# Performance work log

Hardware: AMD Instinct MI355X
Metric: run time of the kernel (lower is better)

## Reference

```python
"""Two layers of a bidirectional hybrid encoder trunk with parallel head groups.

Each layer: pre-RMSNorm -> one combined input projection whose columns are
partitioned between (A) a Fourier token-mixing group (4 channel groups of 64)
and (B) a multi-head latent attention group (6 heads, low-rank q / kv latents,
decoupled shared rotary key, per-head QK RMSNorm, non-causal softmax over all
positions). Each group's output gets a branch RMSNorm, the two are concatenated
(256 + 768 = 1024) and mapped by one output projection into the residual.
Then pre-RMSNorm -> squared-ReLU MLP (hidden 4 * D_MODEL) -> residual.

Inputs: x (BATCH, SEQ, D_MODEL) float32, positions (BATCH, SEQ) int32,
per-layer parameters stacked on a leading DEPTH axis.
Output: (BATCH, SEQ, D_MODEL).
"""
import math
import jax, jax.numpy as jnp
from jax import lax

D_MODEL = 1024
BATCH = 16
SEQ = 2048
DEPTH = 2

F_GROUPS = 4
F_GROUP_DIM = 64
F_WIDTH = F_GROUPS * F_GROUP_DIM
N_HEADS = 6
Q_LORA = 256
KV_LORA = 256
QK_NOPE = 128
QK_ROPE = 64
V_DIM = 128
QK_DIM = QK_NOPE + QK_ROPE
A_WIDTH = N_HEADS * V_DIM
MIX_WIDTH = F_WIDTH + A_WIDTH
IN_WIDTH = F_WIDTH + Q_LORA + KV_LORA + QK_ROPE
ROPE_BASE = 10000.0
Q_BLOCK = 128
MAX_POS_OFFSET = 1024
D_FF = 4 * D_MODEL
EPS = 1e-6


def rms_norm(x, g):
    xf = x.astype(jnp.float32)
    y = xf * lax.rsqrt(jnp.mean(xf * xf, axis=-1, keepdims=True) + EPS)
    return (y * g.astype(jnp.float32)).astype(x.dtype)


def rotary_tables(positions):
    half = QK_ROPE // 2
    inv_freq = ROPE_BASE ** (-jnp.arange(half, dtype=jnp.float32) / half)
    ang = positions.astype(jnp.float32)[..., None] * inv_freq
    return jnp.cos(ang)[:, :, None, :], jnp.sin(ang)[:, :, None, :]


def apply_rotary(x, cos, sin):
    xf = x.astype(jnp.float32)
    x1, x2 = jnp.split(xf, 2, axis=-1)
    out = jnp.concatenate([x1 * cos - x2 * sin, x2 * cos + x1 * sin], axis=-1)
    return out.astype(x.dtype)


def fourier_mixer(u, w_fourier):
    b, s, _ = u.shape
    ug = u.reshape(b, s, F_GROUPS, F_GROUP_DIM).astype(jnp.float32)
    fr = jnp.real(jnp.fft.fft2(ug, axes=(1, 3), norm='ortho'))
    y = jnp.einsum('bsgc,gcd->bsgd', fr, w_fourier.astype(jnp.float32))
    return y.reshape(b, s, F_WIDTH).astype(u.dtype)


def dense_attention(q, k, v):
    b, s, h, dk = q.shape
    dv = v.shape[-1]
    nblk = s // Q_BLOCK
    scale = 1.0 / math.sqrt(dk)
    kf = jnp.transpose(k, (0, 2, 1, 3)).astype(jnp.float32)
    vf = jnp.transpose(v, (0, 2, 1, 3)).astype(jnp.float32)
    qb = jnp.transpose(q, (0, 2, 1, 3)).reshape(b, h, nblk, Q_BLOCK, dk)
    qb = jnp.transpose(qb, (2, 0, 1, 3, 4))

    def one_block(qblk):
        scores = jnp.einsum('bhqd,bhkd->bhqk', qblk.astype(jnp.float32), kf) * scale
        probs = jax.nn.softmax(scores, axis=-1)
        return jnp.einsum('bhqk,bhkd->bhqd', probs, vf)

    o = lax.map(one_block, qb)
    o = jnp.transpose(o, (1, 0, 3, 2, 4)).reshape(b, s, h, dv)
    return o.astype(q.dtype)


def mla_mixer(c_q, c_kv, k_pe, cos, sin, q_a_g, w_q_up, kv_a_g, w_kv_up, q_norm_g, k_norm_g):
    b, s, _ = c_q.shape
    q = (rms_norm(c_q, q_a_g) @ w_q_up).reshape(b, s, N_HEADS, QK_DIM)
    kv = (rms_norm(c_kv, kv_a_g) @ w_kv_up).reshape(b, s, N_HEADS, QK_NOPE + V_DIM)
    k_nope, v = kv[..., :QK_NOPE], kv[..., QK_NOPE:]
    k_pe_h = jnp.broadcast_to(k_pe[:, :, None, :], (b, s, N_HEADS, QK_ROPE))
    k = jnp.concatenate([k_nope, k_pe_h], axis=-1)
    q = rms_norm(q, q_norm_g)
    k = rms_norm(k, k_norm_g)
    q = jnp.concatenate([q[..., :QK_NOPE], apply_rotary(q[..., QK_NOPE:], cos, sin)], axis=-1)
    k = jnp.concatenate([k[..., :QK_NOPE], apply_rotary(k[..., QK_NOPE:], cos, sin)], axis=-1)
    o = dense_attention(q, k, v)
    return o.reshape(b, s, A_WIDTH)


def setup_inputs(seed: int = 0) -> dict:
    key = jax.random.key(seed)
    ks = jax.random.split(key, 18)
    f32 = jnp.float32

    def w(k, shape, fan_in):
        return jax.random.normal(k, shape, f32) * (fan_in ** -0.5)

    def gain(k, shape):
        return 1.0 + 0.05 * jax.random.normal(k, shape, f32)

    x = jax.random.normal(ks[0], (BATCH, SEQ, D_MODEL), f32)
    offsets = jax.random.randint(ks[1], (BATCH, 1), 0, MAX_POS_OFFSET, dtype=jnp.int32)
    positions = (jnp.arange(SEQ, dtype=jnp.int32)[None, :] + offsets).astype(jnp.int32)
    return {
        'x': x,
        'positions': positions,
        'attn_norm_g': gain(ks[2], (DEPTH, D_MODEL)),
        'w_in': w(ks[3], (DEPTH, D_MODEL, IN_WIDTH), D_MODEL),
        'w_fourier': w(ks[4], (DEPTH, F_GROUPS, F_GROUP_DIM, F_GROUP_DIM), F_GROUP_DIM),
        'q_a_g': gain(ks[5], (DEPTH, Q_LORA)),
        'w_q_up': w(ks[6], (DEPTH, Q_LORA, N_HEADS * QK_DIM), Q_LORA),
        'kv_a_g': gain(ks[7], (DEPTH, KV_LORA)),
        'w_kv_up': w(ks[8], (DEPTH, KV_LORA, N_HEADS * (QK_NOPE + V_DIM)), KV_LORA),
        'q_norm_g': gain(ks[9], (DEPTH, QK_DIM)),
        'k_norm_g': gain(ks[10], (DEPTH, QK_DIM)),
        'fourier_out_g': gain(ks[11], (DEPTH, F_WIDTH)),
        'attn_out_g': gain(ks[12], (DEPTH, A_WIDTH)),
        'w_out': w(ks[13], (DEPTH, MIX_WIDTH, D_MODEL), MIX_WIDTH),
        'mlp_norm_g': gain(ks[14], (DEPTH, D_MODEL)),
        'w_mlp_in': w(ks[15], (DEPTH, D_MODEL, D_FF), D_MODEL),
        'w_mlp_out': w(ks[16], (DEPTH, D_FF, D_MODEL), D_FF),
    }


def reference(x, positions, attn_norm_g, w_in, w_fourier, q_a_g, w_q_up, kv_a_g, w_kv_up,
              q_norm_g, k_norm_g, fourier_out_g, attn_out_g, w_out, mlp_norm_g,
              w_mlp_in, w_mlp_out):
    cos, sin = rotary_tables(positions)
    splits = [F_WIDTH, F_WIDTH + Q_LORA, F_WIDTH + Q_LORA + KV_LORA]
    for l in range(DEPTH):
        h = rms_norm(x, attn_norm_g[l])
        z = h @ w_in[l]
        z_f, c_q, c_kv, k_pe = jnp.split(z, splits, axis=-1)
        y_f = rms_norm(fourier_mixer(z_f, w_fourier[l]), fourier_out_g[l])
        y_a = rms_norm(mla_mixer(c_q, c_kv, k_pe, cos, sin, q_a_g[l], w_q_up[l], kv_a_g[l],
                                 w_kv_up[l], q_norm_g[l], k_norm_g[l]), attn_out_g[l])
        x = x + jnp.concatenate([y_f, y_a], axis=-1) @ w_out[l]
        hm = rms_norm(x, mlp_norm_g[l]) @ w_mlp_in[l]
        x = x + jnp.square(jax.nn.relu(hm)) @ w_mlp_out[l]
    return x
```

## Files before the change

kernel.hip:

```cpp
#include <hip/hip_runtime.h>
#include <cstdio>
#include <cstdint>

typedef unsigned short bf16_t;
typedef short bf16x8 __attribute__((ext_vector_type(8)));
typedef float f32x4 __attribute__((ext_vector_type(4)));
typedef unsigned u32x4 __attribute__((ext_vector_type(4)));
typedef unsigned u32x2 __attribute__((ext_vector_type(2)));
#define LAS __attribute__((address_space(3)))

constexpr int BATCH = 16, SEQ = 2048, DM = 1024, T = BATCH * SEQ, DEPTH = 2;
constexpr int FW = 256, QL = 256, KVL = 256, ROPE_D = 64, NOPE = 128, VD = 128, NH = 6, QKD = 192;
constexpr int INW = 832, INWP = 1024, QUPW = NH * QKD  , QUPWP = 1280, KVUPW = NH * 256  , AW = NH * VD  , FF = 4096;
constexpr float EPS = 1e-6f;
constexpr float QSCALE = 0.07216878364870322f * 1.4426950408889634f;
constexpr float DFT_NRM = 0.0027621358640099515f;

constexpr size_t MiB = 1u << 20;
constexpr size_t WS_CTL = 0;
constexpr size_t WS_W = 1 * MiB, LW = 22 * MiB;
constexpr size_t OW_IN = 0, OW_QUP = 2 * MiB, OW_KVUP = OW_QUP + 640 * 1024, OW_OUT = OW_KVUP + 768 * 1024, OW_MI = OW_OUT + 2 * MiB, OW_MO = OW_MI + 8 * MiB, OW_Y = OW_MO + 8 * MiB;
static_assert(OW_Y + 256 * 1024 <= LW, "layer weight block");
constexpr size_t WS_F = 45 * MiB;
constexpr size_t WS_SSQX = 61 * MiB;
constexpr size_t WS_SSQCQ = 63 * MiB, WS_SSQCKV = WS_SSQCQ + 512 * 1024;
constexpr size_t WS_XB = 64 * MiB;
constexpr size_t WS_MIX = 128 * MiB;
constexpr size_t WS_Q = 192 * MiB;
constexpr size_t WS_K = 264 * MiB;
constexpr size_t WS_V = 336 * MiB;
constexpr size_t WS_PQ = 384 * MiB;
constexpr size_t WS_UT = 416 * MiB;
constexpr size_t WS_H = 192 * MiB;
constexpr size_t WS_CQ = 448 * MiB, WS_CKV = 464 * MiB;
constexpr size_t WS_KPE = 480 * MiB;
constexpr size_t WS_ROPE = 484 * MiB;
constexpr size_t WS_SSQPE = 492 * MiB;
constexpr size_t WS_SSQA = WS_SSQPE + 256 * 1024;
constexpr size_t WS_RSTD = 494 * MiB;
constexpr size_t WS_END = 495 * MiB;
constexpr size_t WS_KRAW = 384 * MiB;
constexpr size_t WS_S = 384 * MiB;

__device__ __forceinline__ unsigned f2bf(float f) { unsigned u = __builtin_bit_cast(unsigned, f); return (u + 0x7fffu + ((u >> 16) & 1u)) >> 16; }
__device__ __forceinline__ unsigned pk2(float lo, float hi) { return f2bf(lo) | (f2bf(hi) << 16); }
__device__ __forceinline__ float bf2f(bf16_t h) { return __builtin_bit_cast(float, (unsigned)h << 16); }
__device__ __forceinline__ float add_xor32(float v) { auto rr = __builtin_amdgcn_permlane32_swap(__float_as_uint(v), __float_as_uint(v), false, false); return __uint_as_float(rr[0]) + __uint_as_float(rr[1]); }
__device__ __forceinline__ float add_xor16(float v) { return v + __uint_as_float(__builtin_amdgcn_ds_swizzle(__float_as_uint(v), 0x401F)); }
__device__ __forceinline__ float add_xor1(float v) { return v + __uint_as_float(__builtin_amdgcn_ds_swizzle(__float_as_uint(v), 0x041F)); }
__device__ __forceinline__ float wave_sum(float v) {
#pragma unroll
    for (int o = 1; o < 64; o <<= 1) v += __shfl_xor(v, o);
    return v;
}

struct Params {
    const float* x; const int* pos; const float* in[15];
    float* out; unsigned char* ws; int ph_lo, ph_hi, sub, pad;
};
enum { I_ANG = 0, I_WIN, I_WF, I_QAG, I_WQUP, I_KVAG, I_WKVUP, I_QNG, I_KNG, I_FOG, I_AOG, I_WOUT, I_MNG, I_WMI, I_WMO };

namespace pg8 {
#define PG8_LAS __attribute__((address_space(3)))
typedef unsigned short bf16_t;
typedef short bf16x8 __attribute__((ext_vector_type(8)));
typedef float f32x4 __attribute__((ext_vector_type(4)));
typedef unsigned u32x4 __attribute__((ext_vector_type(4)));
constexpr int BM = 256, BK = 64, HALF = 128, HTB = HALF * BK * 2  , STAGE_BYTES = 8 * HTB, NXCD = 8, WGM = 8;

__host__ __device__ __forceinline__ int lds_byte(int r, int c) { const int st = (r >> 4) * 2 + (c >> 5), rr = r & 15, cc = c & 31, ob = rr * 64 + cc * 2; return st * 1024 + (ob ^ (((ob >> 9) & 1) << 5)); }
__host__ __device__ __forceinline__ void stage_rc(int b, int& R, int& C) { const int st = b / 1024, sb = b % 1024, swz = sb ^ (((sb >> 9) & 1) << 5); R = (st >> 1) * 16 + swz / 64; C = (st & 1) * 32 + (swz % 64) / 2; }
__host__ __device__ __forceinline__ int perm32(int rho) { const int n = rho >> 4, i = rho & 15; return 8 * (i >> 2) + 4 * n + (i & 3); }

struct Unit { int pm, pn; };
struct Gemm { const bf16_t* A; const bf16_t* Bt; int M, N, K; };

struct StaticOrder {
    int nM, nN, nwg, G, c;
    __host__ __device__ void init(int M, int N, int G_, int c_) { nM = M / BM; nN = N / BM; nwg = nM * nN; G = G_; c = c_; }
    __host__ __device__ bool next(int i, Unit& u) const {
        const long L = (long)i * G + c; if (L >= nwg) return false;
        int wgid = (int)L; { const int q = nwg / NXCD, r = nwg % NXCD, xcd = wgid % NXCD, off = wgid / NXCD; wgid = (xcd < r ? xcd * (q + 1) : r * (q + 1) + (xcd - r) * q) + off; }
        const int nig = WGM * nN, gid = wgid / nig, fm = gid * WGM, gsz = (nM - fm) < WGM ? (nM - fm) : WGM;
        u.pm = fm + ((wgid % nig) % gsz); u.pn = (wgid % nig) / gsz; return true;
    }
    __device__ __forceinline__ void a_ready(const Unit&) const {}
    __device__ __forceinline__ void done(const Unit&) const {}
};

template <class Epi, class Sched, bool ALIGN_EPI = false, bool SP2 = false>
__device__ __forceinline__ void gemm_phase(PG8_LAS unsigned char* lds, const Gemm g, const Sched& S, const Epi& E, const int tid) {
    const int wid = __builtin_amdgcn_readfirstlane(tid >> 6), lane = tid & 63, wr = wid >> 2, wc = wid & 3, fr = lane & 15, fq = lane >> 4;
    int K_ = g.K; asm volatile("" : "+s"(K_));
    const int K = K_, nt = K / BK;
    unsigned voffA[2], voffB[2];
#pragma unroll
    for (int i = 0; i < 2; ++i) { int R, C; stage_rc(tid * 16 + i * 8192, R, C); const int Rb = Epi::PERM ? ((R & ~31) + perm32(R & 31)) : R;
        voffA[i] = (unsigned)(R * K + C) * 2u; voffB[i] = (unsigned)(Rb * K + C) * 2u; }
    const size_t kstep = (size_t)(BK * 2);
    const size_t hstep = (size_t)HALF * K * 2;
    const size_t tstep = 2 * hstep;
    const unsigned ldsw = (unsigned)wid * 1024u;
    const int aoff = lds_byte(wr * 64 + fr, fq * 8), boff = lds_byte(wc * 32 + fr, fq * 8);
#define PG8_SA(b, h) (((b) * 2 + (h)) * HTB)
#define PG8_SB(b, h) ((4 + (b) * 2 + (h)) * HTB)
#define PG8_STAGE(bufoff, gbase, voff) do { _Pragma("unroll") for (int _i = 0; _i < 2; ++_i) \
        __builtin_amdgcn_global_load_lds((const unsigned*)((const char*)(gbase) + (voff)[_i]), (PG8_LAS unsigned*)(lds + (bufoff) + ldsw + _i * 8192), 16, 0, 0); } while (0)
#define PG8_LDA(dst, b, h) do { _Pragma("unroll") for (int m = 0; m < 4; ++m) _Pragma("unroll") for (int k = 0; k < 2; ++k) dst[m][k] = *(const PG8_LAS bf16x8*)(lds + PG8_SA(b, h) + aoff + m * 2048 + k * 1024); } while (0)
#define PG8_LDB(dst, b, h) do { _Pragma("unroll") for (int n = 0; n < 2; ++n) _Pragma("unroll") for (int k = 0; k < 2; ++k) dst[n][k] = *(const PG8_LAS bf16x8*)(lds + PG8_SB(b, h) + boff + n * 2048 + k * 1024); } while (0)
#define PG8_MMA(ai, bj, At, Bt) do { __builtin_amdgcn_s_setprio(1); _Pragma("unroll") for (int m = 0; m < 4; ++m) _Pragma("unroll") for (int n = 0; n < 2; ++n) _Pragma("unroll") for (int k = 0; k < 2; ++k) \
        acc[ai][bj][m][n] = __builtin_amdgcn_mfma_f32_16x16x32_bf16(Bt[n][k], At[m][k], acc[ai][bj][m][n], 0, 0, 0); __builtin_amdgcn_s_setprio(0); } while (0)
#define PG8_WAIT_V(n) asm volatile("s_waitcnt vmcnt(" #n ")" ::: "memory")
#define PG8_WAIT_L(n) asm volatile("s_waitcnt lgkmcnt(" #n ")" ::: "memory")
#define PG8_BAR __builtin_amdgcn_s_barrier()
#define PG8_SCHED __builtin_amdgcn_sched_barrier(0)
    Unit cur, nxt; int ui = 0;
    if (!S.next(0, cur)) return;
    f32x4 acc[2][2][4][2];
#pragma unroll
    for (int a = 0; a < 2; ++a)
#pragma unroll
        for (int b = 0; b < 2; ++b)
#pragma unroll
            for (int m = 0; m < 4; ++m)
#pragma unroll
                for (int n = 0; n < 2; ++n) acc[a][b][m][n] = (f32x4){0.f, 0.f, 0.f, 0.f};
    bf16x8 At[4][2], B0[2][2], B1[2][2];
    const char* cA = (const char*)g.A + (size_t)cur.pm * tstep; const char* cB = (const char*)g.Bt + (size_t)cur.pn * tstep;
    S.a_ready(cur);
    if constexpr (SP2) {
        PG8_STAGE(PG8_SB(0, 0), cB, voffB); PG8_STAGE(PG8_SB(0, 1), cB + hstep, voffB); PG8_STAGE(PG8_SA(0, 0), cA, voffA); PG8_STAGE(PG8_SA(0, 1), cA + hstep, voffA);
        if (wr == 1) PG8_BAR;
        PG8_WAIT_V(2); PG8_BAR;
        PG8_STAGE(PG8_SB(1, 0), cB + kstep, voffB); PG8_STAGE(PG8_SA(1, 0), cA + kstep, voffA); PG8_STAGE(PG8_SB(1, 1), cB + hstep + kstep, voffB);
        PG8_WAIT_V(6); PG8_BAR;
    } else {
        PG8_STAGE(PG8_SB(0, 0), cB, voffB); PG8_STAGE(PG8_SA(0, 0), cA, voffA); PG8_STAGE(PG8_SB(0, 1), cB + hstep, voffB); PG8_STAGE(PG8_SA(0, 1), cA + hstep, voffA);
        if (wr == 1) PG8_BAR;
        PG8_WAIT_V(4); PG8_BAR;
        PG8_STAGE(PG8_SB(1, 0), cB + kstep, voffB); PG8_STAGE(PG8_SA(1, 0), cA + kstep, voffA); PG8_STAGE(PG8_SB(1, 1), cB + hstep + kstep, voffB);
        PG8_WAIT_V(6); PG8_BAR;
    }
    for (;;) {
        const bool has_next = S.next(ui + 1, nxt);
        const char* nA = has_next ? (const char*)g.A + (size_t)nxt.pm * tstep : cA; const char* nB = has_next ? (const char*)g.Bt + (size_t)nxt.pn * tstep : cB;
        for (int t = 0; t < nt; t += 2) {
            const bool last = (t == nt - 2);
            const char* a1 = cA + (size_t)(t + 1) * kstep;
            const char* a2 = last ? nA : cA + (size_t)(t + 2) * kstep; const char* b2 = last ? nB : cB + (size_t)(t + 2) * kstep;
            const char* a3 = a2 + kstep; const char* b3 = b2 + kstep;
            if (last && has_next) S.a_ready(nxt);
            if constexpr (SP2) {
            PG8_LDB(B0, 0, 0); PG8_LDB(B1, 0, 1); PG8_SCHED; PG8_LDA(At, 0, 0); PG8_STAGE(PG8_SA(1, 1), a1 + hstep, voffA);
            PG8_WAIT_V(8); PG8_WAIT_L(0); PG8_BAR; PG8_MMA(0, 0, At, B0); PG8_MMA(0, 1, At, B1); PG8_BAR; PG8_SCHED;
            PG8_LDA(At, 0, 1); PG8_STAGE(PG8_SB(0, 0), b2, voffB); PG8_STAGE(PG8_SB(0, 1), b2 + hstep, voffB); PG8_STAGE(PG8_SA(0, 0), a2, voffA);
            PG8_WAIT_V(8); PG8_WAIT_L(0); PG8_BAR; PG8_MMA(1, 0, At, B0); PG8_MMA(1, 1, At, B1); PG8_BAR; PG8_SCHED;
            PG8_LDB(B0, 1, 0); PG8_LDB(B1, 1, 1); PG8_SCHED; PG8_LDA(At, 1, 0); PG8_STAGE(PG8_SA(0, 1), a2 + hstep, voffA);
            PG8_WAIT_V(8); PG8_WAIT_L(0); PG8_BAR; PG8_MMA(0, 0, At, B0); PG8_MMA(0, 1, At, B1); PG8_BAR; PG8_SCHED;
            PG8_LDA(At, 1, 1); PG8_STAGE(PG8_SB(1, 0), b3, voffB); PG8_STAGE(PG8_SB(1, 1), b3 + hstep, voffB); PG8_STAGE(PG8_SA(1, 0), a3, voffA);
            PG8_WAIT_V(8); PG8_WAIT_L(0); PG8_BAR; PG8_MMA(1, 0, At, B0); PG8_MMA(1, 1, At, B1); PG8_BAR; PG8_SCHED;
            } else {
            PG8_LDB(B0, 0, 0); PG8_SCHED; PG8_LDA(At, 0, 0); PG8_STAGE(PG8_SA(1, 1), a1 + hstep, voffA);
            PG8_WAIT_L(8); PG8_BAR; PG8_WAIT_L(0); PG8_MMA(0, 0, At, B0); PG8_BAR; PG8_SCHED;
            PG8_LDB(B1, 0, 1); PG8_STAGE(PG8_SB(0, 0), b2, voffB);
            PG8_BAR; PG8_WAIT_L(0); PG8_MMA(0, 1, At, B1); PG8_BAR;
            PG8_LDA(At, 0, 1); PG8_STAGE(PG8_SA(0, 0), a2, voffA);
            PG8_BAR; PG8_WAIT_L(0); PG8_MMA(1, 0, At, B0); PG8_BAR; PG8_SCHED;
            PG8_STAGE(PG8_SB(0, 1), b2 + hstep, voffB);
            PG8_WAIT_V(6); PG8_BAR; PG8_MMA(1, 1, At, B1); PG8_BAR;
            PG8_LDB(B0, 1, 0); PG8_SCHED; PG8_LDA(At, 1, 0); PG8_STAGE(PG8_SA(0, 1), a2 + hstep, voffA);
            PG8_WAIT_L(8); PG8_BAR; PG8_WAIT_L(0); PG8_MMA(0, 0, At, B0); PG8_BAR; PG8_SCHED;
            PG8_LDB(B1, 1, 1); PG8_STAGE(PG8_SB(1, 0), b3, voffB);
            PG8_BAR; PG8_WAIT_L(0); PG8_MMA(0, 1, At, B1); PG8_BAR;
            PG8_LDA(At, 1, 1); PG8_STAGE(PG8_SA(1, 0), a3, voffA);
            PG8_BAR; PG8_WAIT_L(0); PG8_MMA(1, 0, At, B0); PG8_BAR; PG8_SCHED;
            PG8_STAGE(PG8_SB(1, 1), b3 + hstep, voffB);
            PG8_WAIT_V(6); PG8_BAR; PG8_MMA(1, 1, At, B1); PG8_BAR;
            }
            if constexpr (Epi::MIDK > 0) { if (t + 2 == Epi::MIDK) E.midk(acc, cur, wr, fr); }
        }
        if constexpr (ALIGN_EPI) { if (wr == 0) PG8_BAR; }
        if constexpr (!Epi::AFTER_DRAIN) { E(acc, cur, wr, wc, fr, fq); S.done(cur); }
        if (!has_next) break;
#pragma unroll
        for (int a = 0; a < 2; ++a)
#pragma unroll
            for (int b = 0; b < 2; ++b)
#pragma unroll
                for (int m = 0; m < 4; ++m)
#pragma unroll
                    for (int n = 0; n < 2; ++n) acc[a][b][m][n] = (f32x4){0.f, 0.f, 0.f, 0.f};
        cur = nxt; cA = nA; cB = nB; ++ui;
        if constexpr (ALIGN_EPI) { if (wr == 1) PG8_BAR; }
    }
    PG8_WAIT_V(0);
    if constexpr (!ALIGN_EPI) { if (wr == 0) PG8_BAR; }
    PG8_BAR;
    if constexpr (Epi::AFTER_DRAIN) { E.fused(acc, cur, wr, wc, fr, fq, lds, wid, lane); S.done(cur); }
#undef PG8_SA
#undef PG8_SB
#undef PG8_STAGE
#undef PG8_LDA
#undef PG8_LDB
#undef PG8_MMA
#undef PG8_WAIT_V
#undef PG8_WAIT_L
#undef PG8_BAR
#undef PG8_SCHED
}
}

namespace pg8 {
__device__ __forceinline__ unsigned cvt_pk_bf16(float lo, float hi) { unsigned r; asm volatile("v_cvt_pk_bf16_f32 %0, %1, %2" : "=v"(r) : "v"(lo), "v"(hi)); return r; }
__device__ __forceinline__ u32x4 pack8(const f32x4 a, const f32x4 b) { u32x4 w; w.x = cvt_pk_bf16(a[0], a[1]); w.y = cvt_pk_bf16(a[2], a[3]); w.z = cvt_pk_bf16(b[0], b[1]); w.w = cvt_pk_bf16(b[2], b[3]); return w; }
__device__ __forceinline__ float sum4(const f32x4 a) { return (a[0] + a[1]) + (a[2] + a[3]); }
__device__ __forceinline__ float ssq4(const f32x4 a) { return (a[0] * a[0] + a[1] * a[1]) + (a[2] * a[2] + a[3] * a[3]); }
__device__ __forceinline__ float rstd16(const float* p, float invn) { const f32x4* q = (const f32x4*)p; const f32x4 a = q[0], b = q[1], c = q[2], d = q[3]; return rsqrtf(((sum4(a) + sum4(b)) + (sum4(c) + sum4(d))) * invn + 1e-6f); }
__device__ __forceinline__ float rstd4(const float* p, float invn) { const f32x4 a = *(const f32x4*)p; return rsqrtf(sum4(a) * invn + 1e-6f); }
__device__ __forceinline__ float fq_sum(float s) { return add_xor32(add_xor16(s)); }

#define PG8_EPI_BAR() do { asm volatile("s_waitcnt lgkmcnt(0)" ::: "memory"); __builtin_amdgcn_s_barrier(); asm volatile("" ::: "memory"); } while (0)
typedef float f32x2 __attribute__((ext_vector_type(2)));
typedef unsigned u32x2 __attribute__((ext_vector_type(2)));
__device__ __forceinline__ void rstd8(float (&rs)[2][4], const float* part, int row0, float invn) {
    f32x4 t[2][4];
#pragma unroll
    for (int ai = 0; ai < 2; ++ai)
#pragma unroll
        for (int m = 0; m < 4; ++m) t[ai][m] = *(const f32x4*)(part + (size_t)(row0 + ai * HALF + m * 16) * 4);
#pragma unroll
    for (int ai = 0; ai < 2; ++ai)
#pragma unroll
        for (int m = 0; m < 4; ++m) rs[ai][m] = rsqrtf(sum4(t[ai][m]) * invn + 1e-6f);
}
struct EpiMlpIn { static constexpr bool PERM = true, AFTER_DRAIN = false; static constexpr int MIDK = 0;
    const float* ssqx; bf16_t* H;
    __device__ __forceinline__ void operator()(const f32x4 (&acc)[2][2][4][2], const Unit& u, int wr, int wc, int fr, int fq) const {
        const int row0 = u.pm * BM + wr * 64 + fr, col0 = u.pn * BM + wc * 32 + 8 * fq;
        float rs[2][4]; rstd8(rs, ssqx, row0, 1.f / 1024.f);
#pragma unroll
        for (int ai = 0; ai < 2; ++ai)
#pragma unroll
            for (int m = 0; m < 4; ++m) { bf16_t* rowp = H + (size_t)(row0 + ai * HALF + m * 16) * 4096 + col0;
#pragma unroll
                for (int bj = 0; bj < 2; ++bj) { f32x4 v0 = acc[ai][bj][m][0] * rs[ai][m], v1 = acc[ai][bj][m][1] * rs[ai][m];
#pragma unroll
                    for (int i = 0; i < 4; ++i) { const float a = fmaxf(v0[i], 0.f), b = fmaxf(v1[i], 0.f); v0[i] = a * a; v1[i] = b * b; }
                    *(u32x4*)(rowp + bj * HALF) = pack8(v0, v1); } }
    }
};
template <int MIDK_> struct EpiRes { static constexpr bool PERM = true, AFTER_DRAIN = false; static constexpr int MIDK = MIDK_;
    const float* xf; float* outf; bf16_t* XB; float* ssqx; const float* ssqa; PG8_LAS float* xch;
    __device__ __forceinline__ void midk(f32x4 (&acc)[2][2][4][2], const Unit& u, int wr, int fr) const {
#pragma unroll
        for (int ai = 0; ai < 2; ++ai)
#pragma unroll
            for (int mp = 0; mp < 2; ++mp) { f32x4 a[2], b[2];
#pragma unroll
                for (int k = 0; k < 2; ++k) { const float* q = ssqa + (size_t)(u.pm * BM + ai * HALF + wr * 64 + (2 * mp + k) * 16 + fr) * 8; a[k] = *(const f32x4*)q; b[k] = *(const f32x4*)(q + 4); }
#pragma unroll
                for (int k = 0; k < 2; ++k) { const float rs = rsqrtf((sum4(a[k]) + (b[k][0] + b[k][1])) * (1.f / 768.f) + 1e-6f);
#pragma unroll
                    for (int bj = 0; bj < 2; ++bj)
#pragma unroll
                        for (int n = 0; n < 2; ++n) acc[ai][bj][2 * mp + k][n] *= rs; }
                asm volatile("" ::: "memory"); }
    }
    __device__ __forceinline__ void operator()(const f32x4 (&acc)[2][2][4][2], const Unit& u, int wr, int wc, int fr, int fq) const {
        const int row0 = u.pm * BM + wr * 64 + fr, col0 = u.pn * BM + wc * 32 + 8 * fq;
        PG8_LAS float* xw = xch + (wr * 64 + fr) * 4 + wc; asm volatile("" : "+v"(xw));
#pragma unroll
        for (int ai = 0; ai < 2; ++ai) { f32x4 pre[4][2][2];
            if (xf) {
#pragma unroll
                for (int m = 0; m < 4; ++m)
#pragma unroll
                    for (int bj = 0; bj < 2; ++bj) { const float* q = xf + (size_t)(row0 + ai * HALF + m * 16) * 1024 + col0 + bj * HALF; pre[m][bj][0] = *(const f32x4*)q; pre[m][bj][1] = *(const f32x4*)(q + 4); }
            } else { u32x4 pb[4][2];
#pragma unroll
                for (int m = 0; m < 4; ++m)
#pragma unroll
                    for (int bj = 0; bj < 2; ++bj) pb[m][bj] = *(const u32x4*)(XB + (size_t)(row0 + ai * HALF + m * 16) * 1024 + col0 + bj * HALF);
#pragma unroll
                for (int m = 0; m < 4; ++m)
#pragma unroll
                    for (int bj = 0; bj < 2; ++bj) { const u32x4 w = pb[m][bj];
                        pre[m][bj][0] = (f32x4){__builtin_bit_cast(float, w.x << 16), __builtin_bit_cast(float, w.x & 0xffff0000u), __builtin_bit_cast(float, w.y << 16), __builtin_bit_cast(float, w.y & 0xffff0000u)};
                        pre[m][bj][1] = (f32x4){__builtin_bit_cast(float, w.z << 16), __builtin_bit_cast(float, w.z & 0xffff0000u), __builtin_bit_cast(float, w.w << 16), __builtin_bit_cast(float, w.w & 0xffff0000u)}; }
            }
#pragma unroll
            for (int m = 0; m < 4; ++m) { float s = 0.f;
#pragma unroll
                for (int bj = 0; bj < 2; ++bj) { const size_t off = (size_t)(row0 + ai * HALF + m * 16) * 1024 + col0 + bj * HALF;
                    const f32x4 o0 = pre[m][bj][0] + acc[ai][bj][m][0], o1 = pre[m][bj][1] + acc[ai][bj][m][1];
                    if (outf) { *(f32x4*)(outf + off) = o0; *(f32x4*)(outf + off + 4) = o1; }
                    else { *(u32x4*)(XB + off) = pack8(o0, o1); s += ssq4(o0) + ssq4(o1); } }
                if (!outf) { s = fq_sum(s); if (fq == 0) xw[(ai * HALF + m * 16) * 4] = s; } }
            asm volatile("" ::: "memory"); }
        if (!outf) {
            PG8_EPI_BAR();
            const int t = (wr * 4 + wc) * 64 + fq * 16 + fr;
            if (t < 256) { const f32x4 pz = *(const PG8_LAS f32x4*)(xch + t * 4); ssqx[(size_t)(u.pm * BM + t) * 4 + u.pn] = sum4(pz); }
        }
    }
};
struct EpiIn { static constexpr bool PERM = true, AFTER_DRAIN = false; static constexpr int MIDK = 0;
    const float* ssqx; bf16_t *UT, *CQ, *CKV, *KPER; float *ssqcq, *ssqckv, *ssqpe; const float *gk, *rope;
    __device__ __forceinline__ void operator()(const f32x4 (&acc)[2][2][4][2], const Unit& u, int wr, int wc, int fr, int fq) const {
        const int row0 = u.pm * BM + wr * 64 + fr, c0 = wc * 32 + 8 * fq, pn = u.pn;
        float rs8[2][4]; rstd8(rs8, ssqx, row0, 1.f / 1024.f);
#pragma unroll
        for (int ai = 0; ai < 2; ++ai)
#pragma unroll
            for (int m = 0; m < 4; ++m) { const int row = row0 + ai * HALF + m * 16; const float rs = rs8[ai][m];
                if (pn == 0) { const int b = row >> 11, s = row & 2047; bf16_t* base = UT + ((size_t)(b * 256 + c0)) * 2048 + s;
#pragma unroll
                    for (int bj = 0; bj < 2; ++bj)
#pragma unroll
                        for (int n = 0; n < 2; ++n)
#pragma unroll
                            for (int i = 0; i < 4; ++i) base[(size_t)(bj * HALF + 4 * n + i) * 2048] = (bf16_t)(cvt_pk_bf16(acc[ai][bj][m][n][i] * rs, 0.f) & 0xffffu);
                } else if (pn < 3) { bf16_t* dst = (pn == 1 ? CQ : CKV) + (size_t)row * 256 + c0; float s = 0.f;
#pragma unroll
                    for (int bj = 0; bj < 2; ++bj) { const f32x4 v0 = acc[ai][bj][m][0] * rs, v1 = acc[ai][bj][m][1] * rs; *(u32x4*)(dst + bj * HALF) = pack8(v0, v1); s += ssq4(v0) + ssq4(v1); }
                    s = fq_sum(s); if (fq == 0) (pn == 1 ? ssqcq : ssqckv)[(size_t)row * 4 + wc] = s;
                } else if (wc < 2) { const int j = 16 * wc + 4 * fq; const f32x4 v0 = acc[ai][0][m][0] * rs, v1 = acc[ai][0][m][1] * rs;
                    const f32x4 x1 = v0 * *(const f32x4*)(gk + 128 + j), x2 = v1 * *(const f32x4*)(gk + 160 + j);
                    const f32x4 cs = *(const f32x4*)(rope + (size_t)row * 64 + j), sn = *(const f32x4*)(rope + (size_t)row * 64 + 32 + j);
                    const f32x4 o1 = x1 * cs - x2 * sn, o2 = x2 * cs + x1 * sn;
                    *(u32x2*)(KPER + (size_t)row * 64 + j) = (u32x2){cvt_pk_bf16(o1[0], o1[1]), cvt_pk_bf16(o1[2], o1[3])};
                    *(u32x2*)(KPER + (size_t)row * 64 + 32 + j) = (u32x2){cvt_pk_bf16(o2[0], o2[1]), cvt_pk_bf16(o2[2], o2[3])};
                    float s = fq_sum(ssq4(v0) + ssq4(v1)); if (fq == 0) ssqpe[(size_t)row * 2 + wc] = s; } }
    }
};
struct EpiDft { static constexpr bool PERM = true, AFTER_DRAIN = false; static constexpr int MIDK = 0;
    bf16_t* PQ;
    __device__ __forceinline__ void operator()(const f32x4 (&acc)[2][2][4][2], const Unit& u, int wr, int wc, int fr, int fq) const {
        const int pq = u.pm >> 3, sp0 = (u.pm & 7) * 256 + wr * 64 + fr, b = u.pn;
#pragma unroll
        for (int ai = 0; ai < 2; ++ai)
#pragma unroll
            for (int m = 0; m < 4; ++m) { bf16_t* rowp = PQ + ((size_t)(b * 2048 + sp0 + ai * HALF + m * 16)) * 512 + pq * 256 + wc * 32 + 8 * fq;
#pragma unroll
                for (int bj = 0; bj < 2; ++bj) *(u32x4*)(rowp + bj * HALF) = pack8(acc[ai][bj][m][0], acc[ai][bj][m][1]); }
    }
};
struct EpiQ { static constexpr bool PERM = true, AFTER_DRAIN = false; static constexpr int MIDK = 0;
    const float* ssqcq; bf16_t* Q;
    __device__ __forceinline__ void operator()(const f32x4 (&acc)[2][2][4][2], const Unit& u, int wr, int wc, int fr, int fq) const {
        const int row0 = u.pm * BM + wr * 64 + fr, col0 = u.pn * BM + wc * 32 + 8 * fq;
        float rs[2][4]; rstd8(rs, ssqcq, row0, 1.f / 256.f);
#pragma unroll
        for (int ai = 0; ai < 2; ++ai)
#pragma unroll
            for (int m = 0; m < 4; ++m) { bf16_t* rowp = Q + (size_t)(row0 + ai * HALF + m * 16) * 1152 + col0;
#pragma unroll
                for (int bj = 0; bj < 2; ++bj) if (col0 + bj * HALF < 1152) *(u32x4*)(rowp + bj * HALF) = pack8(acc[ai][bj][m][0] * rs[ai][m], acc[ai][bj][m][1] * rs[ai][m]); }
    }
};
struct EpiKV { static constexpr bool PERM = true, AFTER_DRAIN = false; static constexpr int MIDK = 0;
    const float *ssqckv, *ssqpe, *gk; const bf16_t* KPER; bf16_t *K, *V; PG8_LAS float* xch;
    __device__ __forceinline__ void operator()(const f32x4 (&acc)[2][2][4][2], const Unit& u, int wr, int wc, int fr, int fq) const {
        const int h = u.pn, row0 = u.pm * BM + wr * 64 + fr, c0 = wc * 32 + 8 * fq, j4 = 4 * (4 * wc + fq);
        float rck[2][4]; rstd8(rck, ssqckv, row0, 1.f / 256.f);
        PG8_LAS float* xw = xch + (wr * 64 + fr) * 4 + wc; asm volatile("" : "+v"(xw));
        f32x2 pe2[2][4]; u32x2 kp[2][4];
#pragma unroll
        for (int ai = 0; ai < 2; ++ai)
#pragma unroll
            for (int m = 0; m < 4; ++m) { const int row = row0 + ai * HALF + m * 16; pe2[ai][m] = *(const f32x2*)(ssqpe + (size_t)row * 2); kp[ai][m] = *(const u32x2*)(KPER + (size_t)row * 64 + j4);
                const f32x4 v0 = acc[ai][0][m][0] * rck[ai][m], v1 = acc[ai][0][m][1] * rck[ai][m]; const float s = fq_sum(ssq4(v0) + ssq4(v1));
                if (fq == 0) xw[(ai * HALF + m * 16) * 4] = s; }
        const f32x4 g0 = *(const f32x4*)(gk + c0), g1 = *(const f32x4*)(gk + c0 + 4);
        PG8_EPI_BAR();
        const PG8_LAS float* xr = xw - wc;
#pragma unroll
        for (int ai = 0; ai < 2; ++ai)
#pragma unroll
            for (int m = 0; m < 4; ++m) { const int row = row0 + ai * HALF + m * 16;
                const f32x4 part = *(const PG8_LAS f32x4*)(xr + (ai * HALF + m * 16) * 4);
                const float rc = rck[ai][m], rk = rsqrtf((sum4(part) + (pe2[ai][m][0] + pe2[ai][m][1])) * (1.f / 192.f) + 1e-6f), rr = rc * rk;
                *(u32x4*)(K + (size_t)row * 1152 + h * 192 + c0) = pack8(acc[ai][0][m][0] * rr * g0, acc[ai][0][m][1] * rr * g1);
                *(u32x4*)(V + (size_t)row * 768 + h * 128 + c0) = pack8(acc[ai][1][m][0] * rc, acc[ai][1][m][1] * rc);
                const unsigned a = kp[ai][m][0], b = kp[ai][m][1];
                *(u32x2*)(K + (size_t)row * 1152 + h * 192 + 128 + j4) = (u32x2){cvt_pk_bf16(__builtin_bit_cast(float, a << 16) * rk, __builtin_bit_cast(float, a & 0xffff0000u) * rk),
                                                                               cvt_pk_bf16(__builtin_bit_cast(float, b << 16) * rk, __builtin_bit_cast(float, b & 0xffff0000u) * rk)}; }
    }
};
struct EpiY { static constexpr bool PERM = true, AFTER_DRAIN = false; static constexpr int MIDK = 0;
    bf16_t* MIX; PG8_LAS float* xch;
    __device__ __forceinline__ void operator()(const f32x4 (&acc)[2][2][4][2], const Unit& u, int wr, int wc, int fr, int fq) const {
        const int row0 = u.pm * BM + wr * 64 + fr, c0 = wc * 32 + 8 * fq;
        PG8_LAS float* xw = xch + (wr * 64 + fr) * 4 + wc; asm volatile("" : "+v"(xw));
#pragma unroll
        for (int ai = 0; ai < 2; ++ai)
#pragma unroll
            for (int m = 0; m < 4; ++m) { float s = 0.f;
#pragma unroll
                for (int bj = 0; bj < 2; ++bj) s += ssq4(acc[ai][bj][m][0]) + ssq4(acc[ai][bj][m][1]);
                s = fq_sum(s); if (fq == 0) xw[(ai * HALF + m * 16) * 4] = s; }
        PG8_EPI_BAR();
        const PG8_LAS float* xr = xw - wc;
#pragma unroll
        for (int ai = 0; ai < 2; ++ai)
#pragma unroll
            for (int m = 0; m < 4; ++m) { const int row = row0 + ai * HALF + m * 16;
                const f32x4 part = *(const PG8_LAS f32x4*)(xr + (ai * HALF + m * 16) * 4); const float rf = rsqrtf(sum4(part) * (1.f / 256.f) + 1e-6f);
                bf16_t* rowp = MIX + (size_t)row * 1024 + 768 + c0;
#pragma unroll
                for (int bj = 0; bj < 2; ++bj) *(u32x4*)(rowp + bj * HALF) = pack8(acc[ai][bj][m][0] * rf, acc[ai][bj][m][1] * rf); }
    }
};
}

namespace att {
using f32x16 = __attribute__((ext_vector_type(16))) float;
using s16x4 = __attribute__((ext_vector_type(4))) short;
constexpr int NW = 8, QBLK = 32, KVBLK = 64, LDQ = 1152, LDK = 1152, LDV = 768;
constexpr int SHM_V = KVBLK * 128 * 2, SHM_K = KVBLK * 192 * 2;
constexpr int OFF_V = 0, OFF_K = 2 * SHM_V, OFF_WS = OFF_K + 2 * SHM_K, ATT_LDS = OFF_WS + NW * 64 * 4;
constexpr float THR = 8.f;
__device__ __forceinline__ int k_st(int key, int cc) { const int d0 = cc >> 1, hh = cc & 1; return d0 * 2048 + ((key * 32 + ((hh ^ ((key >> 3) & 1)) * 16)) ^ ((d0 & 1) * 64)); }
#define SBAR() __builtin_amdgcn_sched_barrier(0)
__device__ __forceinline__ int crow(int r, int hi) { return (r & 3) + 8 * (r >> 2) + 4 * hi; }
__device__ __forceinline__ unsigned cvtpk(float lo, float hi) { unsigned r; asm volatile("v_cvt_pk_bf16_f32 %0, %1, %2" : "=v"(r) : "v"(lo), "v"(hi)); return r; }

__device__ __forceinline__ void partialSM(f32x16& p0, f32x16& p1, float& m_reg, float& mn, float& alpha) {
  float pmax = p0[0];
#pragma unroll
  for (int r = 1; r < 16; ++r) pmax = fmaxf(pmax, p0[r]);
#pragma unroll
  for (int r = 0; r < 16; ++r) pmax = fmaxf(pmax, p1[r]);
  { auto rr = __builtin_amdgcn_permlane32_swap(__float_as_uint(pmax), __float_as_uint(pmax), false, false);
    pmax = fmaxf(__uint_as_float(rr[0]), __uint_as_float(rr[1])); }
  if (__builtin_expect(__all(pmax - m_reg <= THR), 1)) { mn = m_reg; alpha = 1.f; }
  else { mn = fmaxf(m_reg, pmax); alpha = __builtin_amdgcn_exp2f(m_reg - mn); m_reg = mn; }
#pragma unroll
  for (int r = 0; r < 16; ++r) p0[r] = p0[r] - mn;
#pragma unroll
  for (int r = 0; r < 16; ++r) p1[r] = p1[r] - mn;
#pragma unroll
  for (int r = 0; r < 16; ++r) p0[r] = __builtin_amdgcn_exp2f(p0[r]);
}
__device__ __forceinline__ void finishSM(f32x16& p0, f32x16& p1, float alpha, float& l_reg, bf16x8& pa0, bf16x8& pa1, bf16x8& pa2, bf16x8& pa3) {
#pragma unroll
  for (int r = 0; r < 16; ++r) p1[r] = __builtin_amdgcn_exp2f(p1[r]);
  float ps = 0;
#pragma unroll
  for (int r = 0; r < 16; ++r) ps += p0[r];
#pragma unroll
  for (int r = 0; r < 16; ++r) ps += p1[r];
  { auto rr = __builtin_amdgcn_permlane32_swap(__float_as_uint(ps), __float_as_uint(ps), false, false);
    ps = __uint_as_float(rr[0]) + __uint_as_float(rr[1]); }
  l_reg = l_reg * alpha + ps;
#define PK4(P, BASE, OUT) do { unsigned a0 = cvtpk(P[BASE + 0], P[BASE + 1]), a1 = cvtpk(P[BASE + 2], P[BASE + 3]);   \
    unsigned b0 = cvtpk(P[BASE + 4], P[BASE + 5]), b1 = cvtpk(P[BASE + 6], P[BASE + 7]);                              \
    auto r0 = __builtin_amdgcn_permlane32_swap(a0, b0, false, false); auto r1 = __builtin_amdgcn_permlane32_swap(a1, b1, false, false); \
    u32x4 w = {r0[0], r1[0], r0[1], r1[1]}; OUT = *reinterpret_cast<bf16x8*>(&w); } while (0)
  PK4(p0, 0, pa0); PK4(p0, 8, pa1); PK4(p1, 0, pa2); PK4(p1, 8, pa3);
#undef PK4
}
__device__ __forceinline__ void qkt(f32x16& p0, f32x16& p1, const LAS char* Ks, const bf16x8* qr, int kb) {
  p0 = f32x16{}; p1 = f32x16{};
  const LAS char* ke = Ks + kb; const LAS char* ko = Ks + (kb ^ 64);
#pragma unroll
  for (int d0 = 0; d0 < 12; ++d0) { const LAS char* a = (d0 & 1) ? ko : ke;
    const bf16x8 b0 = *(const LAS bf16x8*)(a + d0 * 2048);
    const bf16x8 b1 = *(const LAS bf16x8*)(a + d0 * 2048 + 1024);
    p0 = __builtin_amdgcn_mfma_f32_32x32x16_bf16(b0, qr[d0], p0, 0, 0, 0);
    p1 = __builtin_amdgcn_mfma_f32_32x32x16_bf16(b1, qr[d0], p1, 0, 0, 0); }
}
__device__ __forceinline__ int v_st(int k, int c) { const int kk = (k & ~0xC) | ((k & 4) << 1) | ((k & 8) >> 1); return ((kk >> 3) * 4 + (c >> 5)) * 512 + ((kk & 7) * 32 + (c & 31)) * 2; }
__device__ __forceinline__ int v_rd_base(int lane) { return ((lane & 3) << 3) | (((lane >> 2) & 3) << 6) | (((lane >> 4) & 1) << 5) | (((lane >> 5) & 1) << 8); }
constexpr int v_rd_off(int d0, int ks, int half) { return d0 * 512 + ks * 4096 + half * 2048; }
template <int OFF> __device__ __forceinline__ s16x4 tr_read(int vb) {
  s16x4 r; asm volatile("ds_read_b64_tr_b16 %0, %1 offset:%2" : "=&v"(r) : "v"(vb), "i"(OFF) : "memory"); return r;
}
template <int D0> __device__ __forceinline__ void pv_one(f32x16& od, int vb, bf16x8 pa0, bf16x8 pa1, bf16x8 pa2, bf16x8 pa3) {
  const s16x4 l0 = tr_read<v_rd_off(D0, 0, 0)>(vb), h0 = tr_read<v_rd_off(D0, 0, 1)>(vb), l1 = tr_read<v_rd_off(D0, 1, 0)>(vb), h1 = tr_read<v_rd_off(D0, 1, 1)>(vb);
  const s16x4 l2 = tr_read<v_rd_off(D0, 2, 0)>(vb), h2 = tr_read<v_rd_off(D0, 2, 1)>(vb), l3 = tr_read<v_rd_off(D0, 3, 0)>(vb), h3 = tr_read<v_rd_off(D0, 3, 1)>(vb);
  asm volatile("s_waitcnt lgkmcnt(0)" ::: "memory"); SBAR();
#define PK(L, H) (bf16x8){L[0], L[1], L[2], L[3], H[0], H[1], H[2], H[3]}
  od = __builtin_amdgcn_mfma_f32_32x32x16_bf16(pa0, PK(l0, h0), od, 0, 0, 0);
  od = __builtin_amdgcn_mfma_f32_32x32x16_bf16(pa1, PK(l1, h1), od, 0, 0, 0);
  od = __builtin_amdgcn_mfma_f32_32x32x16_bf16(pa2, PK(l2, h2), od, 0, 0, 0);
  od = __builtin_amdgcn_mfma_f32_32x32x16_bf16(pa3, PK(l3, h3), od, 0, 0, 0);
#undef PK
}
__device__ __forceinline__ void pv_d0(f32x16* o, int vb, bf16x8 pa0, bf16x8 pa1, bf16x8 pa2, bf16x8 pa3) {
  pv_one<0>(o[0], vb, pa0, pa1, pa2, pa3); pv_one<1>(o[1], vb, pa0, pa1, pa2, pa3); pv_one<2>(o[2], vb, pa0, pa1, pa2, pa3); pv_one<3>(o[3], vb, pa0, pa1, pa2, pa3);
}

__device__ __forceinline__ void attn_unit(const bf16_t* __restrict__ Qb, const bf16_t* __restrict__ Kh, const bf16_t* __restrict__ Vh, bf16_t* __restrict__ Ob, float* __restrict__ ssq,
                                          const float* __restrict__ gq, const float* __restrict__ rope, LAS char* lds, const int tid) {
  const int wid = tid >> 6, lane = tid & 63, r32 = lane & 31, hi = lane >> 5;
  LAS char* V_lds = lds + OFF_V; LAS char* K_lds = lds + OFF_K;
  LAS float* wsf = (LAS float*)(lds + OFF_WS) + wid * 64; LAS float* li_l = wsf; LAS float* al_l = wsf + 32;
  float m_reg = -1e30f, l_reg = 0; f32x16 o[4] = {}; bf16x8 qr[12];
  {
    const bf16_t* Qw = Qb + (long)(wid * QBLK + r32) * LDQ + hi * 8;
    bf16x8 raw[12]; float ss = 0.f;
#pragma unroll
    for (int d0 = 0; d0 < 12; ++d0) raw[d0] = *reinterpret_cast<const bf16x8*>(Qw + d0 * 16);
#pragma unroll
    for (int d0 = 0; d0 < 12; ++d0)
#pragma unroll
      for (int j = 0; j < 8; ++j) { const float v = bf2f((bf16_t)raw[d0][j]); ss += v * v; }
    ss = add_xor32(ss);
    const float rq = rsqrtf(ss * (1.f / 192.f) + EPS) * QSCALE;
    const float* rp = rope + (long)(wid * QBLK + r32) * 64 + hi * 8;
#pragma unroll
    for (int d0 = 0; d0 < 8; ++d0) { const f32x4 g0 = *(const f32x4*)(gq + d0 * 16 + hi * 8), g1 = *(const f32x4*)(gq + d0 * 16 + hi * 8 + 4); float v[8];
#pragma unroll
      for (int j = 0; j < 8; ++j) v[j] = bf2f((bf16_t)raw[d0][j]) * rq * (j < 4 ? g0[j] : g1[j - 4]);
      u32x4 w = {cvtpk(v[0], v[1]), cvtpk(v[2], v[3]), cvtpk(v[4], v[5]), cvtpk(v[6], v[7])}; qr[d0] = *reinterpret_cast<bf16x8*>(&w);
      if (d0 & 1) asm volatile("" ::: "memory"); }
#pragma unroll
    for (int dd = 0; dd < 2; ++dd) {
      const f32x4 ga0 = *(const f32x4*)(gq + 128 + dd * 16 + hi * 8), ga1 = *(const f32x4*)(gq + 128 + dd * 16 + hi * 8 + 4);
      const f32x4 gb0 = *(const f32x4*)(gq + 160 + dd * 16 + hi * 8), gb1 = *(const f32x4*)(gq + 160 + dd * 16 + hi * 8 + 4);
      const f32x4 c0 = *(const f32x4*)(rp + dd * 16), c1 = *(const f32x4*)(rp + dd * 16 + 4), s0 = *(const f32x4*)(rp + 32 + dd * 16), s1 = *(const f32x4*)(rp + 32 + dd * 16 + 4);
      float o1[8], o2[8];
#pragma unroll
      for (int j = 0; j < 8; ++j) { const float x1 = bf2f((bf16_t)raw[8 + dd][j]) * rq * (j < 4 ? ga0[j] : ga1[j - 4]), x2 = bf2f((bf16_t)raw[10 + dd][j]) * rq * (j < 4 ? gb0[j] : gb1[j - 4]);
        const float c = j < 4 ? c0[j] : c1[j - 4], s = j < 4 ? s0[j] : s1[j - 4]; o1[j] = x1 * c - x2 * s; o2[j] = x2 * c + x1 * s; }
      u32x4 w1 = {cvtpk(o1[0], o1[1]), cvtpk(o1[2], o1[3]), cvtpk(o1[4], o1[5]), cvtpk(o1[6], o1[7])}; qr[8 + dd] = *reinterpret_cast<bf16x8*>(&w1);
      u32x4 w2 = {cvtpk(o2[0], o2[1]), cvtpk(o2[2], o2[3]), cvtpk(o2[4], o2[5]), cvtpk(o2[6], o2[7])}; qr[10 + dd] = *reinterpret_cast<bf16x8*>(&w2);
      asm volatile("" ::: "memory");
    }
  }
  int t1 = tid; asm volatile("" : "+v"(t1));
  const int sr = t1 >> 4, sc = (t1 & 15) * 8, vst0 = v_st(sr, sc), vst1 = v_st(32 + sr, sc);
  int kgo[3], kst[3];
#pragma unroll
  for (int i = 0; i < 3; ++i) { const int c = t1 + 512 * i, rest = c >> 3, key2 = rest / 6, cch = rest - key2 * 6, key = key2 * 2 + ((c >> 2) & 1), cc = cch * 4 + (c & 3); kgo[i] = key * LDK + cc * 8; kst[i] = k_st(key, cc); }
  const int kb = (t1 & 31) * 32 + ((((t1 >> 5) & 1) ^ ((t1 >> 3) & 1)) * 16);
  const int vb0 = (int)(unsigned)(size_t)V_lds + v_rd_base(t1 & 63);
  bf16x8 sv0, sv1, sk0, sk1, sk2;
#define SLOAD(k0) do { sv0 = *reinterpret_cast<const bf16x8*>(&Vh[(long)((k0) + sr) * LDV + sc]); sv1 = *reinterpret_cast<const bf16x8*>(&Vh[(long)((k0) + 32 + sr) * LDV + sc]); \
    sk0 = *reinterpret_cast<const bf16x8*>(&Kh[(long)(k0) * LDK + kgo[0]]); sk1 = *reinterpret_cast<const bf16x8*>(&Kh[(long)(k0) * LDK + kgo[1]]); sk2 = *reinterpret_cast<const bf16x8*>(&Kh[(long)(k0) * LDK + kgo[2]]); } while (0)
#define SWRITE(b) do { *(LAS bf16x8*)(V_lds + (b) * SHM_V + vst0) = sv0; *(LAS bf16x8*)(V_lds + (b) * SHM_V + vst1) = sv1; \
    *(LAS bf16x8*)(K_lds + (b) * SHM_K + kst[0]) = sk0; *(LAS bf16x8*)(K_lds + (b) * SHM_K + kst[1]) = sk1; *(LAS bf16x8*)(K_lds + (b) * SHM_K + kst[2]) = sk2; } while (0)
#define SWAIT() asm volatile("s_waitcnt vmcnt(0)" ::: "memory")
#define RESC(a) do { if (__any((a) < 1.f)) { if (hi == 0) al_l[r32] = (a); asm volatile("s_waitcnt lgkmcnt(0)" ::: "memory"); \
    _Pragma("unroll") for (int d = 0; d < 4; ++d) _Pragma("unroll") for (int r = 0; r < 16; ++r) o[d][r] *= al_l[crow(r, hi)]; } } while (0)
  f32x16 pA0, pA1, pB0, pB1; float mnA, mnB, alA, alB; bf16x8 pa0, pa1, pa2, pa3; constexpr int NT = SEQ / KVBLK;
  SLOAD(0); SWAIT(); SWRITE(0); __syncthreads();
  qkt(pA0, pA1, K_lds, qr, kb); partialSM(pA0, pA1, m_reg, mnA, alA);
  SLOAD(KVBLK); SWAIT(); SWRITE(1); __syncthreads();
  for (int j = 1; j + 1 < NT; j += 2) {
    SBAR(); qkt(pB0, pB1, K_lds + SHM_K, qr, kb);
    finishSM(pA0, pA1, alA, l_reg, pa0, pa1, pa2, pa3); SBAR();
    SLOAD((j + 1) * KVBLK); SBAR();
    pv_d0(o, vb0, pa0, pa1, pa2, pa3); partialSM(pB0, pB1, m_reg, mnB, alB);
    __syncthreads(); SWAIT(); SWRITE(0);
    RESC(alB); __syncthreads();
    SBAR(); qkt(pA0, pA1, K_lds, qr, kb);
    finishSM(pB0, pB1, alB, l_reg, pa0, pa1, pa2, pa3); SBAR();
    SLOAD((j + 2) * KVBLK); SBAR();
    pv_d0(o, vb0 + SHM_V, pa0, pa1, pa2, pa3); partialSM(pA0, pA1, m_reg, mnA, alA);
    __syncthreads(); SWAIT(); SWRITE(1);
    RESC(alA); __syncthreads();
  }
  SBAR(); qkt(pB0, pB1, K_lds + SHM_K, qr, kb);
  finishSM(pA0, pA1, alA, l_reg, pa0, pa1, pa2, pa3); SBAR();
  pv_d0(o, vb0, pa0, pa1, pa2, pa3); partialSM(pB0, pB1, m_reg, mnB, alB);
  __syncthreads(); RESC(alB);
  finishSM(pB0, pB1, alB, l_reg, pa0, pa1, pa2, pa3); SBAR();
  pv_d0(o, vb0 + SHM_V, pa0, pa1, pa2, pa3);
  if (hi == 0) li_l[r32] = l_reg;
  __syncthreads();
  { int t2 = tid; asm volatile("" : "+v"(t2));
  const int wid = t2 >> 6, lane = t2 & 63, r32 = lane & 31, hi = lane >> 5;
  LAS float* li_l = (LAS float*)(lds + OFF_WS) + wid * 64;
  LAS bf16_t* stg = (LAS bf16_t*)(lds + wid * 8192);
#pragma unroll
  for (int r = 0; r < 16; ++r) { const int orow = crow(r, hi); const float rl = __builtin_amdgcn_rcpf(li_l[orow]);
#pragma unroll
    for (int d0 = 0; d0 < 4; ++d0) stg[orow * 128 + d0 * 32 + r32] = (bf16_t)(cvtpk(o[d0][r] * rl, 0.f) & 0xffffu); }
  asm volatile("s_waitcnt lgkmcnt(0)" ::: "memory");
  { const int row = lane >> 1, half = lane & 1; const LAS u32x4* src = (const LAS u32x4*)(stg + row * 128 + half * 64); float s = 0.f;
    bf16_t* orow = Ob + (long)(wid * QBLK + row) * 1024 + half * 64;
#pragma unroll
    for (int i = 0; i < 8; ++i) { const u32x4 v = src[i]; *(u32x4*)(orow + i * 8) = v;
#pragma unroll
      for (int e = 0; e < 4; ++e) { const float a = __builtin_bit_cast(float, v[e] << 16), b = __builtin_bit_cast(float, v[e] & 0xffff0000u); s += a * a + b * b; } }
    s = add_xor1(s);
    if (half == 0) ssq[(long)(wid * QBLK + row) * 8] = s; }
  }
  __syncthreads();
#undef SLOAD
#undef SWRITE
#undef SWAIT
#undef RESC
}
#undef SBAR
}

constexpr int NWAVES = 8, MK_THREADS = NWAVES * 64;
constexpr int MK_LDS = 147456, XCH_OFF = 131072, MISC_OFF = XCH_OFF + 4096, CW_BAR = 4096, CTL_ZERO_BYTES = 65536;

__device__ __forceinline__ void tr_item(const float* W, int K, int N, int koff, const float* g1, const float* g2, int ksplit, bf16_t* WT, LAS float* scr, int item, int lane, int perm_from = 1 << 30) {
    const int nblk = N / 32, kb = item / nblk, nb = item % nblk, k0 = 64 * kb, n0 = 32 * nb;
#pragma unroll 8
    for (int i = 0; i < 32; ++i) {
        const int kk = 2 * i + (lane >> 5), kp = k0 + kk, ks = (kp + koff) & (K - 1);
        const float g = g1 ? (kp < ksplit ? g1[kp] : g2[kp - ksplit]) : 1.f;
        int nc = n0 + (lane & 31); if (nc >= perm_from) { const int c = nc - perm_from; nc = perm_from + ((c >> 2) & 1) * 32 + 16 * (c >> 5) + 4 * ((c >> 3) & 3) + (c & 3); }
        scr[kk * 33 + (lane & 31)] = W[(size_t)ks * N + nc] * g;
    }
    asm volatile("s_waitcnt lgkmcnt(0)" ::: "memory");
    const int c = lane & 7;
#pragma unroll
    for (int j = 0; j < 4; ++j) {
        const int n = (lane >> 3) + 8 * j; const LAS float* s = scr + (8 * c) * 33 + n;
        u32x4 o; o.x = pk2(s[0 * 33], s[1 * 33]); o.y = pk2(s[2 * 33], s[3 * 33]); o.z = pk2(s[4 * 33], s[5 * 33]); o.w = pk2(s[6 * 33], s[7 * 33]);
        *(u32x4*)(WT + (size_t)(n0 + n) * K + k0 + 8 * c) = o;
    }
    asm volatile("s_waitcnt lgkmcnt(0)" ::: "memory");
}

__device__ __forceinline__ void phase_prologue(const Params& p, LAS unsigned char* lds, const int tid) {
    const int lane = tid & 63, wave = tid >> 6;
    const int G = gridDim.x, gw = blockIdx.x * NWAVES + wave, NGW = G * NWAVES;
    const int gt = blockIdx.x * MK_THREADS + tid, NGT = G * MK_THREADS;
    LAS float* tab = (LAS float*)lds;
    LAS float* scr = (LAS float*)(lds + 8192 + wave * 8704);
    for (int j = tid; j < 2048; j += MK_THREADS) tab[j] = cospif((float)j * (1.0f / 1024.0f));
    __syncthreads();
    unsigned char* ws = p.ws;
    {
        constexpr int I_IN = 16 * 26, I_QU = 4 * 36, I_KV = 4 * 48, I_OUT = 16 * 32, I_MI = 16 * 128, I_MO = 64 * 32, I_L = I_IN + I_QU + I_KV + I_OUT + I_MI + I_MO;
        for (int it = gw; it < DEPTH * I_L; it += NGW) {
            const int l = it / I_L; int r = it % I_L; unsigned char* wl = ws + WS_W + (size_t)l * LW;
            if (r < I_IN) { tr_item(p.in[I_WIN] + (size_t)l * DM * INW, DM, INW, 0, p.in[I_ANG] + l * DM, nullptr, DM, (bf16_t*)(wl + OW_IN), scr, r, lane, 768); continue; } r -= I_IN;
            if (r < I_QU) { tr_item(p.in[I_WQUP] + (size_t)l * QL * QUPW, QL, QUPW, 0, p.in[I_QAG] + l * QL, nullptr, QL, (bf16_t*)(wl + OW_QUP), scr, r, lane); continue; } r -= I_QU;
            if (r < I_KV) { tr_item(p.in[I_WKVUP] + (size_t)l * KVL * KVUPW, KVL, KVUPW, 0, p.in[I_KVAG] + l * KVL, nullptr, KVL, (bf16_t*)(wl + OW_KVUP), scr, r, lane); continue; } r -= I_KV;
            if (r < I_OUT) { tr_item(p.in[I_WOUT] + (size_t)l * DM * DM, DM, DM, FW, p.in[I_AOG] + l * AW, p.in[I_FOG] + l * FW, AW, (bf16_t*)(wl + OW_OUT), scr, r, lane); continue; } r -= I_OUT;
            if (r < I_MI) { tr_item(p.in[I_WMI] + (size_t)l * DM * FF, DM, FF, 0, p.in[I_MNG] + l * DM, nullptr, DM, (bf16_t*)(wl + OW_MI), scr, r, lane); continue; } r -= I_MI;
            tr_item(p.in[I_WMO] + (size_t)l * FF * DM, FF, DM, 0, nullptr, nullptr, FF, (bf16_t*)(wl + OW_MO), scr, r, lane);
        }
    }
    {
        constexpr int C_IN = (INWP - INW) * DM / 8, C_QU = (QUPWP - QUPW) * QL / 8, C_L = C_IN + C_QU;
        for (int i = gt; i < DEPTH * C_L; i += NGT) {
            const int l = i / C_L, r = i % C_L; unsigned char* wl = ws + WS_W + (size_t)l * LW;
            u32x4* dst = (r < C_IN) ? (u32x4*)(wl + OW_IN + (size_t)INW * DM * 2) + r : (u32x4*)(wl + OW_QUP + (size_t)QUPW * QL * 2) + (r - C_IN);
            *dst = (u32x4){0u, 0u, 0u, 0u};
        }
    }
    {
        bf16_t* F = (bf16_t*)(ws + WS_F);
        for (int ci = gt; ci < 4096 * 256; ci += NGT) {
            const int r = ci >> 8, s0 = (ci & 255) * 8, pq = r >> 11, sp = r & 2047, sh = pq ? 1536 : 0;
            float v[8];
#pragma unroll
            for (int e = 0; e < 8; ++e) v[e] = tab[(sp * (s0 + e) + sh) & 2047];
            u32x4 o; o.x = pk2(v[0], v[1]); o.y = pk2(v[2], v[3]); o.z = pk2(v[4], v[5]); o.w = pk2(v[6], v[7]);
            *(u32x4*)(F + (size_t)r * 2048 + s0) = o;
        }
    }
    {
        for (int i = gt; i < DEPTH * 256 * 512; i += NGT) {
            const int l = i / (256 * 512), r = i % (256 * 512), n = r >> 9, k = r & 511, g = n >> 6, d = n & 63, pq = k >> 8, g2 = (k >> 6) & 3, c = k & 63;
            float acc = 0.f;
            if (g2 == g) {
                const float* wf = p.in[I_WF] + ((size_t)(l * 4 + g) * 64) * 64 + d;
                const int sh = pq ? 1536 : 0;
                for (int c2 = 0; c2 < 64; ++c2) acc += tab[((((c * c2) & 63) * 32) + sh) & 2047] * wf[(size_t)c2 * 64];
                acc *= pq ? -DFT_NRM : DFT_NRM;
            }
            ((bf16_t*)(ws + WS_W + (size_t)l * LW + OW_Y))[r] = (bf16_t)f2bf(acc);
        }
    }
    {
        bf16_t* XB = (bf16_t*)(ws + WS_XB); float* SSQ = (float*)(ws + WS_SSQX);
        for (int m = gw; m < T; m += NGW) {
            const f32x4* xr = (const f32x4*)(p.x + (size_t)m * DM) + lane; f32x4 v[4]; float s = 0.f;
#pragma unroll
            for (int j = 0; j < 4; ++j) { v[j] = xr[64 * j]; s += (v[j].x * v[j].x + v[j].y * v[j].y) + (v[j].z * v[j].z + v[j].w * v[j].w); }
            s = wave_sum(s);
            u32x2* o8 = (u32x2*)(XB + (size_t)m * DM) + lane;
#pragma unroll
            for (int j = 0; j < 4; ++j) o8[64 * j] = (u32x2){pk2(v[j].x, v[j].y), pk2(v[j].z, v[j].w)};
            if (lane < 4) SSQ[(size_t)m * 4 + lane] = lane == 0 ? s : 0.f;
        }
    }
    {
        float* R = (float*)(ws + WS_ROPE);
        for (int i = gt; i < T * 32; i += NGT) {
            const int row = i >> 5, j = i & 31;
            const float inv = powf(10000.0f, -(float)j * (1.0f / 32.0f));
            const float ang = (float)p.pos[row] * inv;
            R[(size_t)row * 64 + j] = cosf(ang); R[(size_t)row * 64 + 32 + j] = sinf(ang);
        }
    }
}

#define XB_TMO      128
#define XB_XCNT(j)  (256  + 64 * (j))
#define XB_XSUB(j)  (1280 + 64 * (j))
#define XB_XGEN(j)  (2304 + 64 * (j))
#define XB_TOP      3328
#define XB_TOPGEN   3392
#define XCD_BAR_WORDS 3456
#define XB_SPIN_CAP (1u << 18)

__device__ __forceinline__ unsigned xb_ld(unsigned* p)              { return __hip_atomic_load(p, __ATOMIC_RELAXED, __HIP_MEMORY_SCOPE_AGENT); }
__device__ __forceinline__ unsigned xb_add(unsigned* p, unsigned v) { return __hip_atomic_fetch_add(p, v, __ATOMIC_RELAXED, __HIP_MEMORY_SCOPE_AGENT); }
__device__ __forceinline__ unsigned xb_xcc_id() { return (unsigned)__builtin_amdgcn_s_getreg((3 << 11) | 20) & 0xFu; }
#define XB_SPIN(cond, bar) do { unsigned _sp = 0; while (cond) { __builtin_amdgcn_s_sleep(1); \
    if ((++_sp & 255u) == 0u) { if (xb_ld(&(bar)[XB_TMO])) break; if (_sp > XB_SPIN_CAP) { atomicAdd(&(bar)[XB_TMO], 1u); break; } } } } while (0)

struct XcdBarrier {
    unsigned* bar; unsigned x;
    volatile LAS unsigned* st;
};

__device__ __forceinline__ XcdBarrier xcd_barrier_post(unsigned* bar, volatile LAS unsigned* st) {
    XcdBarrier b; b.bar = bar; b.x = xb_xcc_id(); b.st = st;
    if (threadIdx.x == 0) (void)xb_add(&bar[XB_XCNT(b.x)], 1u);
    return b;
}
__device__ __forceinline__ void xcd_barrier_complete(unsigned* bar, unsigned x, unsigned& nloc, unsigned& nx) {
    const unsigned G = gridDim.x * gridDim.y * gridDim.z;
    unsigned sum, cnt, mine, sp = 0u;
    for (;;) {
        sum = 0u; cnt = 0u; mine = 0u;
#pragma unroll
        for (unsigned j = 0; j < 16; ++j) { const unsigned c = xb_ld(&bar[XB_XCNT(j)]); sum += c; cnt += (c > 0u) ? 1u : 0u; mine = (j == x) ? c : mine; }
        if (sum == G) break;
        __builtin_amdgcn_s_sleep(1);
        if ((++sp & 255u) == 0u) { if (xb_ld(&bar[XB_TMO])) break; if (sp > XB_SPIN_CAP) { atomicAdd(&bar[XB_TMO], 1u); break; } }
    }
    nloc = mine > 0u ? mine : 1u; nx = cnt > 0u ? cnt : 1u;
}

__device__ __forceinline__ void xcd_barrier(const XcdBarrier& b) {
    asm volatile("s_waitcnt vmcnt(0)" ::: "memory");
    __syncthreads();
    if (threadIdx.x == 0) {
        unsigned* bar = b.bar;
        __builtin_amdgcn_s_waitcnt(0);
        unsigned nloc = b.st[0], nx = b.st[1];
        if (nloc == 0u) { xcd_barrier_complete(bar, b.x, nloc, nx); b.st[0] = nloc; b.st[1] = nx; }
        const unsigned old = xb_add(&bar[XB_XSUB(b.x)], 1u);
        const unsigned gen = old / nloc;
        if (old + 1u == (gen + 1u) * nloc) {
            __builtin_amdgcn_fence(__ATOMIC_RELEASE, "agent");
            asm volatile("s_waitcnt vmcnt(0)" ::: "memory");
            const unsigned og = xb_add(&bar[XB_TOP], 1u);
            const unsigned tg = og / nx;
            if (og + 1u == (tg + 1u) * nx) xb_add(&bar[XB_TOPGEN], 1u);
            else XB_SPIN(xb_ld(&bar[XB_TOPGEN]) == tg, bar);
            __builtin_amdgcn_fence(__ATOMIC_ACQUIRE, "agent");
            xb_add(&bar[XB_XGEN(b.x)], 1u);
            asm volatile("s_waitcnt vmcnt(0)" ::: "memory");
        } else {
            XB_SPIN(xb_ld(&bar[XB_XGEN(b.x)]) == gen, bar);
            __builtin_amdgcn_fence(__ATOMIC_ACQUIRE, "agent");
            asm volatile("s_waitcnt vmcnt(0)" ::: "memory");
        }
    }
    __syncthreads();
}

constexpr int N_PHASES = 1 + 6 * DEPTH;
#ifndef DUP_PH
#define DUP_PH -1
#define DUP_SUB 7
#endif
#ifndef PHM
#define PHM 0xffff
#endif
__global__ void __launch_bounds__(MK_THREADS, 2) mk(Params p) {
    extern __shared__ __attribute__((aligned(16))) unsigned char lds_raw[];
    LAS unsigned char* lds = (LAS unsigned char*)lds_raw;
    const int G = gridDim.x, bid = blockIdx.x;
#define BP(off) ((bf16_t*)(ws + (off)))
#define FP(off) ((float*)(ws + (off)))
    volatile LAS unsigned* MISC = (volatile LAS unsigned*)(lds + MISC_OFF);
    if (threadIdx.x < 32) MISC[threadIdx.x] = 0u;
    __syncthreads();
    const XcdBarrier bar = xcd_barrier_post((unsigned*)(p.ws + WS_CTL) + CW_BAR, MISC + 8);
    if (p.ph_lo == 0) {
        phase_prologue(p, lds, threadIdx.x);
        if (p.ph_hi > 1) xcd_barrier(bar);
    }
    for (int ph = p.ph_lo < 1 ? 1 : p.ph_lo; ph < p.ph_hi; ++ph) {
        for (int rep = 0; rep < ((ph == DUP_PH) ? 2 : 1); ++rep) {
            const int sub = rep == 0 ? p.sub : DUP_SUB; if (rep) __syncthreads();
        int tid = threadIdx.x; asm volatile("" : "+v"(tid));
        unsigned char* ws; { unsigned long long w_ = (unsigned long long)p.ws; asm volatile("" : "+s"(w_)); ws = (unsigned char*)(__attribute__((address_space(1))) unsigned char*)w_; }
            const int l = (ph - 1) / 6, s = (ph - 1) % 6;
            unsigned char* wl = ws + WS_W + (size_t)l * LW;
            pg8::StaticOrder S;
            if (s == 0 && ((PHM & 1) != 0)) {
                pg8::Gemm g{BP(WS_XB), (const bf16_t*)(wl + OW_IN), T, INWP, DM}; S.init(T, INWP, G, bid);
                pg8::EpiIn E{FP(WS_SSQX), BP(WS_UT), BP(WS_CQ), BP(WS_CKV), BP(WS_KPE), FP(WS_SSQCQ), FP(WS_SSQCKV), FP(WS_SSQPE), p.in[I_KNG] + l * QKD, FP(WS_ROPE)};
                pg8::gemm_phase<pg8::EpiIn, pg8::StaticOrder, true, true>(lds, g, S, E, tid);
            } else if (s == 1 && ((PHM & 2) != 0)) {
                if ((sub & 1) && ((PHM & 64) != 0)) { pg8::Gemm g{BP(WS_F), BP(WS_UT), 4096, 4096, 2048}; S.init(4096, 4096, G, bid); pg8::EpiDft E{BP(WS_PQ)};
                    pg8::gemm_phase<pg8::EpiDft, pg8::StaticOrder, true, true>(lds, g, S, E, tid); }
                if ((sub & 2) && ((PHM & 128) != 0)) { pg8::Gemm g{BP(WS_CQ), (const bf16_t*)(wl + OW_QUP), T, QUPWP, QL}; S.init(T, QUPWP, G, bid); pg8::EpiQ E{FP(WS_SSQCQ), BP(WS_Q)};
                    pg8::gemm_phase<pg8::EpiQ, pg8::StaticOrder, true, true>(lds, g, S, E, tid); }
                if ((sub & 4) && ((PHM & 512) != 0)) { pg8::Gemm g{BP(WS_CKV), (const bf16_t*)(wl + OW_KVUP), T, KVUPW, KVL}; S.init(T, KVUPW, G, bid);
                    pg8::EpiKV E{FP(WS_SSQCKV), FP(WS_SSQPE), p.in[I_KNG] + l * QKD, BP(WS_KPE), BP(WS_K), BP(WS_V), (LAS float*)(lds + XCH_OFF)};
                    pg8::gemm_phase<pg8::EpiKV, pg8::StaticOrder, true, true>(lds, g, S, E, tid); }
            } else if (s == 2 && ((PHM & 4) != 0)) {
                if ((sub & 1) && ((PHM & 1024) != 0)) {
                    const int vcu = (G % 8 == 0) ? (bid % 8) * (G / 8) + bid / 8 : bid;
                    for (int ui = vcu; ui < BATCH * NH * 8; ui += G) { const int bh = ui >> 3, qb = ui & 7, b = bh / NH, h = bh - b * NH; const size_t row0 = (size_t)b * SEQ + qb * 256;
                        att::attn_unit(BP(WS_Q) + row0 * QUPW + h * QKD, BP(WS_K) + (size_t)b * SEQ * QUPW + h * QKD, BP(WS_V) + (size_t)b * SEQ * AW + h * VD, BP(WS_MIX) + row0 * 1024 + h * VD,
                                       FP(WS_SSQA) + row0 * 8 + h, p.in[I_QNG] + l * QKD, FP(WS_ROPE) + row0 * 64, (LAS char*)lds, tid); }
                }
                if ((sub & 2) && ((PHM & 2048) != 0)) { pg8::Gemm g{BP(WS_PQ), (const bf16_t*)(wl + OW_Y), T, 256, 512}; S.init(T, 256, G, bid);
                    pg8::EpiY E{BP(WS_MIX), (LAS float*)(lds + XCH_OFF)};
                    pg8::gemm_phase<pg8::EpiY, pg8::StaticOrder, true, true>(lds, g, S, E, tid); }
            } else if (s == 3 && ((PHM & 8) != 0)) {
                pg8::Gemm g{BP(WS_MIX), (const bf16_t*)(wl + OW_OUT), T, DM, DM}; S.init(T, DM, G, bid);
                pg8::EpiRes<12> E{l == 0 ? p.x : nullptr, nullptr, BP(WS_XB), FP(WS_SSQX), FP(WS_SSQA), (LAS float*)(lds + XCH_OFF)};
                pg8::gemm_phase<pg8::EpiRes<12>, pg8::StaticOrder, true, true>(lds, g, S, E, tid);
            } else if (s == 4 && ((PHM & 16) != 0)) {
                pg8::Gemm g{BP(WS_XB), (const bf16_t*)(wl + OW_MI), T, FF, DM}; S.init(T, FF, G, bid);
                pg8::EpiMlpIn E{FP(WS_SSQX), BP(WS_H)};
                pg8::gemm_phase<pg8::EpiMlpIn, pg8::StaticOrder, true, true>(lds, g, S, E, tid);
            } else if ((PHM & 32) != 0) {
                pg8::Gemm g{BP(WS_H), (const bf16_t*)(wl + OW_MO), T, DM, FF}; S.init(T, DM, G, bid);
                pg8::EpiRes<0> E{nullptr, l == DEPTH - 1 ? p.out : nullptr, BP(WS_XB), FP(WS_SSQX), nullptr, (LAS float*)(lds + XCH_OFF)};
                pg8::gemm_phase<pg8::EpiRes<0>, pg8::StaticOrder, true, true>(lds, g, S, E, tid);
            }
        }
        if (ph + 1 < p.ph_hi) xcd_barrier(bar); else __syncthreads();
    }
}


extern "C" void kernel_launch(void* const* d_in, const int* in_sizes, int n_in, void* d_out, int out_size, void* d_ws, size_t ws_size, hipStream_t stream) {
    static int grid = 0;
    if (grid == 0) {
        if (n_in != 17 || in_sizes[0] != T * DM || out_size != T * DM || ws_size < WS_END) {
            fprintf(stderr, "kernel_launch: shape/workspace mismatch: n_in %d in0 %d out %d ws %zu (need %zu)\n", n_in, n_in > 0 ? in_sizes[0] : -1, out_size, ws_size, (size_t)WS_END);
            grid = -1; return; }
        if (hipFuncSetAttribute((const void*)mk, hipFuncAttributeMaxDynamicSharedMemorySize, MK_LDS) != hipSuccess) { fprintf(stderr, "kernel_launch: hipFuncSetAttribute failed\n"); grid = -1; return; }
        int dev = 0, cus = 0, per_cu = 0;
        if (hipGetDevice(&dev) != hipSuccess || hipDeviceGetAttribute(&cus, hipDeviceAttributeMultiprocessorCount, dev) != hipSuccess) { fprintf(stderr, "kernel_launch: device query failed\n"); grid = -1; return; }
        if (hipOccupancyMaxActiveBlocksPerMultiprocessor(&per_cu, (const void*)mk, MK_THREADS, MK_LDS) != hipSuccess || per_cu < 1) { fprintf(stderr, "kernel_launch: occupancy query says %d blocks per CU\n", per_cu); grid = -1; return; }
        grid = cus;
    }
    if (grid < 0) return;
    Params p{};
    p.x = (const float*)d_in[0]; p.pos = (const int*)d_in[1];
    for (int i = 0; i < 15; ++i) p.in[i] = (const float*)d_in[2 + i];
    p.out = (float*)d_out; p.ws = (unsigned char*)d_ws; p.ph_lo = 0; p.ph_hi = N_PHASES; p.sub = 7; p.pad = 0;
    if (hipMemsetAsync((char*)d_ws + WS_CTL, 0, CTL_ZERO_BYTES, stream) != hipSuccess) { fprintf(stderr, "kernel_launch: hipMemsetAsync failed\n"); return; }
    hipLaunchKernelGGL(mk, dim3(grid), dim3(MK_THREADS), MK_LDS, stream, p);
    const hipError_t le = hipPeekAtLastError();
    if (le != hipSuccess) fprintf(stderr, "kernel_launch: launch failed: %s (grid %d)\n", hipGetErrorName(le), grid);
}
```

Measured before the change: 2.354 ms.

## Stream attention K/V tiles via direct global-to-LDS loads with triple buffering

Attention K/V staging moves from register loads plus LDS stores to global_load_lds DMA into a three-slot ring. QK^T LDS fragment reads are now software-pipelined against the MFMAs. Epilogue structs drop their many workspace pointers in favour of one scalar base pointer, and input pointers are read from the kernarg segment, to cut register pressure. The intent is to hide K/V load latency and remove VGPR staging cost, at the price of more LDS use, a new swizzle layout, and unused probe launch paths behind macros.

```diff
diff --git a/kernel.hip b/kernel.hip
--- a/kernel.hip
+++ b/kernel.hip
@@ -59,6 +59,10 @@
     float* out; unsigned char* ws; int ph_lo, ph_hi, sub, pad;
 };
 enum { I_ANG = 0, I_WIN, I_WF, I_QAG, I_WQUP, I_KVAG, I_WKVUP, I_QNG, I_KNG, I_FOG, I_AOG, I_WOUT, I_MNG, I_WMI, I_WMO };
+__device__ __forceinline__ const float* karg_in(int i) {
+    const volatile unsigned long long* ka = (const volatile unsigned long long*)__builtin_amdgcn_kernarg_segment_ptr();
+    return (const float*)(__attribute__((address_space(1))) const float*)ka[2 + i];
+}
 
 namespace pg8 {
 #define PG8_LAS __attribute__((address_space(3)))
@@ -234,40 +238,46 @@
         for (int m = 0; m < 4; ++m) rs[ai][m] = rsqrtf(sum4(t[ai][m]) * invn + 1e-6f);
 }
 struct EpiMlpIn { static constexpr bool PERM = true, AFTER_DRAIN = false; static constexpr int MIDK = 0;
-    const float* ssqx; bf16_t* H;
+    unsigned char* ws;
+    __device__ __forceinline__ void operator()(const f32x4 (&acc)[2][2][4][2], const Unit& u, int wr, int wc, int fr, int fq) const {
+        unsigned char* wsl; { unsigned long long w_ = (unsigned long long)ws; asm volatile("" : "+s"(w_)); wsl = (unsigned char*)(__attribute__((address_space(1))) unsigned char*)w_; }
+        const float* ssqx = (const float*)(wsl + WS_SSQX); bf16_t* H = (bf16_t*)(wsl + WS_H);
+        const int row0 = u.pm * BM + wr * 64 + fr, col0 = u.pn * BM + wc * 32 + 8 * fq;
+        float rs[2][4]; rstd8(rs, ssqx, row0, 1.f / 1024.f);
+#pragma unroll
+        for (int ai = 0; ai < 2; ++ai)
+#pragma unroll
+            for (int m = 0; m < 4; ++m) { bf16_t* rowp = H + (size_t)(row0 + ai * HALF + m * 16) * 4096 + col0;
+#pragma unroll
+                for (int bj = 0; bj < 2; ++bj) { f32x4 v0 = acc[ai][bj][m][0] * rs[ai][m], v1 = acc[ai][bj][m][1] * rs[ai][m];
+#pragma unroll
+                    for (int i = 0; i < 4; ++i) { const float a = fmaxf(v0[i], 0.f), b = fmaxf(v1[i], 0.f); v0[i] = a * a; v1[i] = b * b; }
+                    *(u32x4*)(rowp + bj * HALF) = pack8(v0, v1); } }
+    }
+};
+template <int MIDK_> struct EpiRes { static constexpr bool PERM = true, AFTER_DRAIN = false; static constexpr int MIDK = MIDK_;
+    unsigned char* ws; const float* xf; float* outf; PG8_LAS float* xch;
+    __device__ __forceinline__ void midk(f32x4 (&acc)[2][2][4][2], const Unit& u, int wr, int fr) const {
+        unsigned char* wsl; { unsigned long long w_ = (unsigned long long)ws; asm volatile("" : "+s"(w_)); wsl = (unsigned char*)(__attribute__((address_space(1))) unsigned char*)w_; }
+        const float* ssqa = (const float*)(wsl + WS_SSQA);
+#pragma unroll
+        for (int ai = 0; ai < 2; ++ai)
+#pragma unroll
+            for (int mp = 0; mp < 2; ++mp) { f32x4 a[2], b[2];
+#pragma unroll
+                for (int k = 0; k < 2; ++k) { const float* q = ssqa + (size_t)(u.pm * BM + ai * HALF + wr * 64 + (2 * mp + k) * 16 + fr) * 8; a[k] = *(const f32x4*)q; b[k] = *(const f32x4*)(q + 4); }
+#pragma unroll
+                for (int k = 0; k < 2; ++k) { const float rs = rsqrtf((sum4(a[k]) + (b[k][0] + b[k][1])) * (1.f / 768.f) + 1e-6f);
+#pragma unroll
+                    for (int bj = 0; bj < 2; ++bj)
+#pragma unroll
+                        for (int n = 0; n < 2; ++n) acc[ai][bj][2 * mp + k][n] *= rs; }
+                asm volatile("" ::: "memory"); }
+    }
     __device__ __forceinline__ void operator()(const f32x4 (&acc)[2][2][4][2], const Unit& u, int wr, int wc, int fr, int fq) const {
         const int row0 = u.pm * BM + wr * 64 + fr, col0 = u.pn * BM + wc * 32 + 8 * fq;
-        float rs[2][4]; rstd8(rs, ssqx, row0, 1.f / 1024.f);
-#pragma unroll
-        for (int ai = 0; ai < 2; ++ai)
-#pragma unroll
-            for (int m = 0; m < 4; ++m) { bf16_t* rowp = H + (size_t)(row0 + ai * HALF + m * 16) * 4096 + col0;
-#pragma unroll
-                for (int bj = 0; bj < 2; ++bj) { f32x4 v0 = acc[ai][bj][m][0] * rs[ai][m], v1 = acc[ai][bj][m][1] * rs[ai][m];
-#pragma unroll
-                    for (int i = 0; i < 4; ++i) { const float a = fmaxf(v0[i], 0.f), b = fmaxf(v1[i], 0.f); v0[i] = a * a; v1[i] = b * b; }
-                    *(u32x4*)(rowp + bj * HALF) = pack8(v0, v1); } }
-    }
-};
-template <int MIDK_> struct EpiRes { static constexpr bool PERM = true, AFTER_DRAIN = false; static constexpr int MIDK = MIDK_;
-    const float* xf; float* outf; bf16_t* XB; float* ssqx; const float* ssqa; PG8_LAS float* xch;
-    __device__ __forceinline__ void midk(f32x4 (&acc)[2][2][4][2], const Unit& u, int wr, int fr) const {
-#pragma unroll
-        for (int ai = 0; ai < 2; ++ai)
-#pragma unroll
-            for (int mp = 0; mp < 2; ++mp) { f32x4 a[2], b[2];
-#pragma unroll
-                for (int k = 0; k < 2; ++k) { const float* q = ssqa + (size_t)(u.pm * BM + ai * HALF + wr * 64 + (2 * mp + k) * 16 + fr) * 8; a[k] = *(const f32x4*)q; b[k] = *(const f32x4*)(q + 4); }
-#pragma unroll
-                for (int k = 0; k < 2; ++k) { const float rs = rsqrtf((sum4(a[k]) + (b[k][0] + b[k][1])) * (1.f / 768.f) + 1e-6f);
-#pragma unroll
-                    for (int bj = 0; bj < 2; ++bj)
-#pragma unroll
-                        for (int n = 0; n < 2; ++n) acc[ai][bj][2 * mp + k][n] *= rs; }
-                asm volatile("" ::: "memory"); }
-    }
-    __device__ __forceinline__ void operator()(const f32x4 (&acc)[2][2][4][2], const Unit& u, int wr, int wc, int fr, int fq) const {
-        const int row0 = u.pm * BM + wr * 64 + fr, col0 = u.pn * BM + wc * 32 + 8 * fq;
+        unsigned char* wsl; { unsigned long long w_ = (unsigned long long)ws; asm volatile("" : "+s"(w_)); wsl = (unsigned char*)(__attribute__((address_space(1))) unsigned char*)w_; }
+        bf16_t* XB = (bf16_t*)(wsl + WS_XB); float* ssqx = (float*)(wsl + WS_SSQX);
         PG8_LAS float* xw = xch + (wr * 64 + fr) * 4 + wc; asm volatile("" : "+v"(xw));
 #pragma unroll
         for (int ai = 0; ai < 2; ++ai) { f32x4 pre[4][2][2];
@@ -305,8 +315,11 @@
     }
 };
 struct EpiIn { static constexpr bool PERM = true, AFTER_DRAIN = false; static constexpr int MIDK = 0;
-    const float* ssqx; bf16_t *UT, *CQ, *CKV, *KPER; float *ssqcq, *ssqckv, *ssqpe; const float *gk, *rope;
+    unsigned char* ws; const float* gk;
     __device__ __forceinline__ void operator()(const f32x4 (&acc)[2][2][4][2], const Unit& u, int wr, int wc, int fr, int fq) const {
+        unsigned char* wsl; { unsigned long long w_ = (unsigned long long)ws; asm volatile("" : "+s"(w_)); wsl = (unsigned char*)(__attribute__((address_space(1))) unsigned char*)w_; }
+        const float* ssqx = (const float*)(wsl + WS_SSQX); bf16_t *UT = (bf16_t*)(wsl + WS_UT), *CQ = (bf16_t*)(wsl + WS_CQ), *CKV = (bf16_t*)(wsl + WS_CKV), *KPER = (bf16_t*)(wsl + WS_KPE);
+        float *ssqcq = (float*)(wsl + WS_SSQCQ), *ssqckv = (float*)(wsl + WS_SSQCKV), *ssqpe = (float*)(wsl + WS_SSQPE); const float* rope = (const float*)(wsl + WS_ROPE);
         const int row0 = u.pm * BM + wr * 64 + fr, c0 = wc * 32 + 8 * fq, pn = u.pn;
         float rs8[2][4]; rstd8(rs8, ssqx, row0, 1.f / 1024.f);
 #pragma unroll
@@ -334,8 +347,10 @@
     }
 };
 struct EpiDft { static constexpr bool PERM = true, AFTER_DRAIN = false; static constexpr int MIDK = 0;
-    bf16_t* PQ;
+    unsigned char* ws;
     __device__ __forceinline__ void operator()(const f32x4 (&acc)[2][2][4][2], const Unit& u, int wr, int wc, int fr, int fq) const {
+        unsigned char* wsl; { unsigned long long w_ = (unsigned long long)ws; asm volatile("" : "+s"(w_)); wsl = (unsigned char*)(__attribute__((address_space(1))) unsigned char*)w_; }
+        bf16_t* PQ = (bf16_t*)(wsl + WS_PQ);
         const int pq = u.pm >> 3, sp0 = (u.pm & 7) * 256 + wr * 64 + fr, b = u.pn;
 #pragma unroll
         for (int ai = 0; ai < 2; ++ai)
@@ -346,8 +361,10 @@
     }
 };
 struct EpiQ { static constexpr bool PERM = true, AFTER_DRAIN = false; static constexpr int MIDK = 0;
-    const float* ssqcq; bf16_t* Q;
+    unsigned char* ws;
     __device__ __forceinline__ void operator()(const f32x4 (&acc)[2][2][4][2], const Unit& u, int wr, int wc, int fr, int fq) const {
+        unsigned char* wsl; { unsigned long long w_ = (unsigned long long)ws; asm volatile("" : "+s"(w_)); wsl = (unsigned char*)(__attribute__((address_space(1))) unsigned char*)w_; }
+        const float* ssqcq = (const float*)(wsl + WS_SSQCQ); bf16_t* Q = (bf16_t*)(wsl + WS_Q);
         const int row0 = u.pm * BM + wr * 64 + fr, col0 = u.pn * BM + wc * 32 + 8 * fq;
         float rs[2][4]; rstd8(rs, ssqcq, row0, 1.f / 256.f);
 #pragma unroll
@@ -359,8 +376,10 @@
     }
 };
 struct EpiKV { static constexpr bool PERM = true, AFTER_DRAIN = false; static constexpr int MIDK = 0;
-    const float *ssqckv, *ssqpe, *gk; const bf16_t* KPER; bf16_t *K, *V; PG8_LAS float* xch;
+    unsigned char* ws; const float* gk; PG8_LAS float* xch;
     __device__ __forceinline__ void operator()(const f32x4 (&acc)[2][2][4][2], const Unit& u, int wr, int wc, int fr, int fq) const {
+        unsigned char* wsl; { unsigned long long w_ = (unsigned long long)ws; asm volatile("" : "+s"(w_)); wsl = (unsigned char*)(__attribute__((address_space(1))) unsigned char*)w_; }
+        const float *ssqckv = (const float*)(wsl + WS_SSQCKV), *ssqpe = (const float*)(wsl + WS_SSQPE); const bf16_t* KPER = (const bf16_t*)(wsl + WS_KPE); bf16_t *K = (bf16_t*)(wsl + WS_K), *V = (bf16_t*)(wsl + WS_V);
         const int h = u.pn, row0 = u.pm * BM + wr * 64 + fr, c0 = wc * 32 + 8 * fq, j4 = 4 * (4 * wc + fq);
         float rck[2][4]; rstd8(rck, ssqckv, row0, 1.f / 256.f);
         PG8_LAS float* xw = xch + (wr * 64 + fr) * 4 + wc; asm volatile("" : "+v"(xw));
@@ -388,8 +407,10 @@
     }
 };
 struct EpiY { static constexpr bool PERM = true, AFTER_DRAIN = false; static constexpr int MIDK = 0;
-    bf16_t* MIX; PG8_LAS float* xch;
+    unsigned char* ws; PG8_LAS float* xch;
     __device__ __forceinline__ void operator()(const f32x4 (&acc)[2][2][4][2], const Unit& u, int wr, int wc, int fr, int fq) const {
+        unsigned char* wsl; { unsigned long long w_ = (unsigned long long)ws; asm volatile("" : "+s"(w_)); wsl = (unsigned char*)(__attribute__((address_space(1))) unsigned char*)w_; }
+        bf16_t* MIX = (bf16_t*)(wsl + WS_MIX);
         const int row0 = u.pm * BM + wr * 64 + fr, c0 = wc * 32 + 8 * fq;
         PG8_LAS float* xw = xch + (wr * 64 + fr) * 4 + wc; asm volatile("" : "+v"(xw));
 #pragma unroll
@@ -418,9 +439,8 @@
 using s16x4 = __attribute__((ext_vector_type(4))) short;
 constexpr int NW = 8, QBLK = 32, KVBLK = 64, LDQ = 1152, LDK = 1152, LDV = 768;
 constexpr int SHM_V = KVBLK * 128 * 2, SHM_K = KVBLK * 192 * 2;
-constexpr int OFF_V = 0, OFF_K = 2 * SHM_V, OFF_WS = OFF_K + 2 * SHM_K, ATT_LDS = OFF_WS + NW * 64 * 4;
+constexpr int OFF_K = 0, OFF_V = 3 * SHM_K, OFF_WS = OFF_V + 3 * SHM_V, ATT_LDS = OFF_WS + NW * 64 * 4;
 constexpr float THR = 8.f;
-__device__ __forceinline__ int k_st(int key, int cc) { const int d0 = cc >> 1, hh = cc & 1; return d0 * 2048 + ((key * 32 + ((hh ^ ((key >> 3) & 1)) * 16)) ^ ((d0 & 1) * 64)); }
 #define SBAR() __builtin_amdgcn_sched_barrier(0)
 __device__ __forceinline__ int crow(int r, int hi) { return (r & 3) + 8 * (r >> 2) + 4 * hi; }
 __device__ __forceinline__ unsigned cvtpk(float lo, float hi) { unsigned r; asm volatile("v_cvt_pk_bf16_f32 %0, %1, %2" : "=v"(r) : "v"(lo), "v"(hi)); return r; }
@@ -460,17 +480,24 @@
   PK4(p0, 0, pa0); PK4(p0, 8, pa1); PK4(p1, 0, pa2); PK4(p1, 8, pa3);
 #undef PK4
 }
-__device__ __forceinline__ void qkt(f32x16& p0, f32x16& p1, const LAS char* Ks, const bf16x8* qr, int kb) {
+__device__ __forceinline__ void qkt(f32x16& p0, f32x16& p1, const LAS char* Ks, const bf16x8* qr, int kb0, int kb1, int kb2, int kb3) {
   p0 = f32x16{}; p1 = f32x16{};
-  const LAS char* ke = Ks + kb; const LAS char* ko = Ks + (kb ^ 64);
-#pragma unroll
-  for (int d0 = 0; d0 < 12; ++d0) { const LAS char* a = (d0 & 1) ? ko : ke;
-    const bf16x8 b0 = *(const LAS bf16x8*)(a + d0 * 2048);
-    const bf16x8 b1 = *(const LAS bf16x8*)(a + d0 * 2048 + 1024);
-    p0 = __builtin_amdgcn_mfma_f32_32x32x16_bf16(b0, qr[d0], p0, 0, 0, 0);
-    p1 = __builtin_amdgcn_mfma_f32_32x32x16_bf16(b1, qr[d0], p1, 0, 0, 0); }
-}
-__device__ __forceinline__ int v_st(int k, int c) { const int kk = (k & ~0xC) | ((k & 4) << 1) | ((k & 8) >> 1); return ((kk >> 3) * 4 + (c >> 5)) * 512 + ((kk & 7) * 32 + (c & 31)) * 2; }
+  const LAS char* k0 = Ks + kb0; const LAS char* k1 = Ks + kb1; const LAS char* k2 = Ks + kb2; const LAS char* k3 = Ks + kb3;
+  bf16x8 fa[4], fb[4];
+#define QK_LD(F, g) do { F[0] = *(const LAS bf16x8*)((((2 * (g)) & 3) == 0 ? k0 : k2) + ((2 * (g)) >> 2) * 8192); F[1] = *(const LAS bf16x8*)((((2 * (g)) & 3) == 0 ? k0 : k2) + ((2 * (g)) >> 2) * 8192 + 4096); \
+    F[2] = *(const LAS bf16x8*)((((2 * (g)) & 3) == 0 ? k1 : k3) + ((2 * (g)) >> 2) * 8192); F[3] = *(const LAS bf16x8*)((((2 * (g)) & 3) == 0 ? k1 : k3) + ((2 * (g)) >> 2) * 8192 + 4096); } while (0)
+#define QK_MM(F, g) do { p0 = __builtin_amdgcn_mfma_f32_32x32x16_bf16(F[0], qr[2 * (g)], p0, 0, 0, 0); p1 = __builtin_amdgcn_mfma_f32_32x32x16_bf16(F[1], qr[2 * (g)], p1, 0, 0, 0); \
+    p0 = __builtin_amdgcn_mfma_f32_32x32x16_bf16(F[2], qr[2 * (g) + 1], p0, 0, 0, 0); p1 = __builtin_amdgcn_mfma_f32_32x32x16_bf16(F[3], qr[2 * (g) + 1], p1, 0, 0, 0); } while (0)
+  QK_LD(fa, 0); SBAR();
+  QK_LD(fb, 1); SBAR(); QK_MM(fa, 0); SBAR();
+  QK_LD(fa, 2); SBAR(); QK_MM(fb, 1); SBAR();
+  QK_LD(fb, 3); SBAR(); QK_MM(fa, 2); SBAR();
+  QK_LD(fa, 4); SBAR(); QK_MM(fb, 3); SBAR();
+  QK_LD(fb, 5); SBAR(); QK_MM(fa, 4); SBAR();
+  QK_MM(fb, 5);
+#undef QK_LD
+#undef QK_MM
+}
 __device__ __forceinline__ int v_rd_base(int lane) { return ((lane & 3) << 3) | (((lane >> 2) & 3) << 6) | (((lane >> 4) & 1) << 5) | (((lane >> 5) & 1) << 8); }
 constexpr int v_rd_off(int d0, int ks, int half) { return d0 * 512 + ks * 4096 + half * 2048; }
 template <int OFF> __device__ __forceinline__ s16x4 tr_read(int vb) {
@@ -491,12 +518,23 @@
   pv_one<0>(o[0], vb, pa0, pa1, pa2, pa3); pv_one<1>(o[1], vb, pa0, pa1, pa2, pa3); pv_one<2>(o[2], vb, pa0, pa1, pa2, pa3); pv_one<3>(o[3], vb, pa0, pa1, pa2, pa3);
 }
 
-__device__ __forceinline__ void attn_unit(const bf16_t* __restrict__ Qb, const bf16_t* __restrict__ Kh, const bf16_t* __restrict__ Vh, bf16_t* __restrict__ Ob, float* __restrict__ ssq,
+template <int VAR> __device__ __forceinline__ void attn_unit(const bf16_t* __restrict__ Qb, const bf16_t* __restrict__ Kh, const bf16_t* __restrict__ Vh, bf16_t* __restrict__ Ob, float* __restrict__ ssq,
                                           const float* __restrict__ gq, const float* __restrict__ rope, LAS char* lds, const int tid) {
-  const int wid = tid >> 6, lane = tid & 63, r32 = lane & 31, hi = lane >> 5;
+  const int wid = __builtin_amdgcn_readfirstlane(tid >> 6), lane = tid & 63, r32 = lane & 31, hi = lane >> 5;
   LAS char* V_lds = lds + OFF_V; LAS char* K_lds = lds + OFF_K;
   LAS float* wsf = (LAS float*)(lds + OFF_WS) + wid * 64; LAS float* li_l = wsf; LAS float* al_l = wsf + 32;
   float m_reg = -1e30f, l_reg = 0; f32x16 o[4] = {}; bf16x8 qr[12];
+  const bf16_t* ksrc; const bf16_t* vsrc0; const bf16_t* vsrc1;
+  { const int key = wid * 8 + (lane >> 3), c3 = (lane & 7) ^ ((key >> 1) & 7); ksrc = Kh + (long)key * LDK + c3 * 8;
+    const int q4 = (lane & 31) >> 2, cc = 32 * (lane >> 5) + 8 * (lane & 3);
+    { const int p = wid, kk = 8 * (p >> 1) + q4, key2 = (kk & ~0xC) | ((kk & 4) << 1) | ((kk & 8) >> 1); vsrc0 = Vh + (long)key2 * LDV + 64 * (p & 1) + cc; }
+    { const int p = wid + 8, kk = 8 * (p >> 1) + q4, key2 = (kk & ~0xC) | ((kk & 4) << 1) | ((kk & 8) >> 1); vsrc1 = Vh + (long)key2 * LDV + 64 * (p & 1) + cc; } }
+#define GLDS(gp, ldsoff) __builtin_amdgcn_global_load_lds((const unsigned*)(gp), (LAS unsigned*)(lds + (ldsoff)), 16, 0, 0)
+#define DMA_K(t, slot) do { const bf16_t* g_ = ksrc + (long)(t) * (KVBLK * LDK); const int o_ = OFF_K + (slot) * SHM_K + wid * 1024; \
+    GLDS(g_, o_); GLDS(g_ + 64, o_ + 8192); GLDS(g_ + 128, o_ + 16384); } while (0)
+#define DMA_V(t, slot) do { const int o_ = OFF_V + (slot) * SHM_V + wid * 1024; GLDS(vsrc0 + (long)(t) * (KVBLK * LDV), o_); GLDS(vsrc1 + (long)(t) * (KVBLK * LDV), o_ + 8192); } while (0)
+#define WAIT_BAR(N) asm volatile("s_waitcnt vmcnt(" #N ") lgkmcnt(0)\n\ts_barrier" ::: "memory")
+  DMA_K(0, 0); DMA_V(0, 0); DMA_K(1, 1);
   {
     const bf16_t* Qw = Qb + (long)(wid * QBLK + r32) * LDQ + hi * 8;
     bf16x8 raw[12]; float ss = 0.f;
@@ -530,46 +568,41 @@
     }
   }
   int t1 = tid; asm volatile("" : "+v"(t1));
-  const int sr = t1 >> 4, sc = (t1 & 15) * 8, vst0 = v_st(sr, sc), vst1 = v_st(32 + sr, sc);
-  int kgo[3], kst[3];
-#pragma unroll
-  for (int i = 0; i < 3; ++i) { const int c = t1 + 512 * i, rest = c >> 3, key2 = rest / 6, cch = rest - key2 * 6, key = key2 * 2 + ((c >> 2) & 1), cc = cch * 4 + (c & 3); kgo[i] = key * LDK + cc * 8; kst[i] = k_st(key, cc); }
-  const int kb = (t1 & 31) * 32 + ((((t1 >> 5) & 1) ^ ((t1 >> 3) & 1)) * 16);
   const int vb0 = (int)(unsigned)(size_t)V_lds + v_rd_base(t1 & 63);
-  bf16x8 sv0, sv1, sk0, sk1, sk2;
-#define SLOAD(k0) do { sv0 = *reinterpret_cast<const bf16x8*>(&Vh[(long)((k0) + sr) * LDV + sc]); sv1 = *reinterpret_cast<const bf16x8*>(&Vh[(long)((k0) + 32 + sr) * LDV + sc]); \
-    sk0 = *reinterpret_cast<const bf16x8*>(&Kh[(long)(k0) * LDK + kgo[0]]); sk1 = *reinterpret_cast<const bf16x8*>(&Kh[(long)(k0) * LDK + kgo[1]]); sk2 = *reinterpret_cast<const bf16x8*>(&Kh[(long)(k0) * LDK + kgo[2]]); } while (0)
-#define SWRITE(b) do { *(LAS bf16x8*)(V_lds + (b) * SHM_V + vst0) = sv0; *(LAS bf16x8*)(V_lds + (b) * SHM_V + vst1) = sv1; \
-    *(LAS bf16x8*)(K_lds + (b) * SHM_K + kst[0]) = sk0; *(LAS bf16x8*)(K_lds + (b) * SHM_K + kst[1]) = sk1; *(LAS bf16x8*)(K_lds + (b) * SHM_K + kst[2]) = sk2; } while (0)
-#define SWAIT() asm volatile("s_waitcnt vmcnt(0)" ::: "memory")
+  const int kg_ = ((t1 & 31) >> 1) & 7, kr_ = (t1 & 31) * 128, kh_ = (t1 >> 5) & 1;
+  const int kb0 = kr_ + (((0 + kh_) ^ kg_) << 4), kb1 = kr_ + (((2 + kh_) ^ kg_) << 4), kb2 = kr_ + (((4 + kh_) ^ kg_) << 4), kb3 = kr_ + (((6 + kh_) ^ kg_) << 4);
 #define RESC(a) do { if (__any((a) < 1.f)) { if (hi == 0) al_l[r32] = (a); asm volatile("s_waitcnt lgkmcnt(0)" ::: "memory"); \
     _Pragma("unroll") for (int d = 0; d < 4; ++d) _Pragma("unroll") for (int r = 0; r < 16; ++r) o[d][r] *= al_l[crow(r, hi)]; } } while (0)
-  f32x16 pA0, pA1, pB0, pB1; float mnA, mnB, alA, alB; bf16x8 pa0, pa1, pa2, pa3; constexpr int NT = SEQ / KVBLK;
-  SLOAD(0); SWAIT(); SWRITE(0); __syncthreads();
-  qkt(pA0, pA1, K_lds, qr, kb); partialSM(pA0, pA1, m_reg, mnA, alA);
-  SLOAD(KVBLK); SWAIT(); SWRITE(1); __syncthreads();
-  for (int j = 1; j + 1 < NT; j += 2) {
-    SBAR(); qkt(pB0, pB1, K_lds + SHM_K, qr, kb);
-    finishSM(pA0, pA1, alA, l_reg, pa0, pa1, pa2, pa3); SBAR();
-    SLOAD((j + 1) * KVBLK); SBAR();
-    pv_d0(o, vb0, pa0, pa1, pa2, pa3); partialSM(pB0, pB1, m_reg, mnB, alB);
-    __syncthreads(); SWAIT(); SWRITE(0);
-    RESC(alB); __syncthreads();
-    SBAR(); qkt(pA0, pA1, K_lds, qr, kb);
-    finishSM(pB0, pB1, alB, l_reg, pa0, pa1, pa2, pa3); SBAR();
-    SLOAD((j + 2) * KVBLK); SBAR();
-    pv_d0(o, vb0 + SHM_V, pa0, pa1, pa2, pa3); partialSM(pA0, pA1, m_reg, mnA, alA);
-    __syncthreads(); SWAIT(); SWRITE(1);
-    RESC(alA); __syncthreads();
+  f32x16 p0, p1; float mn, al; bf16x8 pa0, pa1, pa2, pa3; constexpr int NT = SEQ / KVBLK;
+  const int grp = wid >> 2;
+#define BAR_ONLY() asm volatile("s_waitcnt lgkmcnt(0)\n\ts_barrier" ::: "memory")
+  WAIT_BAR(0);
+  if (grp == 1) BAR_ONLY();
+  __builtin_amdgcn_s_setprio(1); qkt(p0, p1, K_lds, qr, kb0, kb1, kb2, kb3); __builtin_amdgcn_s_setprio(0);
+#define KEEP16(x) asm volatile("" : "+v"(x))
+  BAR_ONLY();
+  DMA_K(2, 2); DMA_V(1, 1);
+  partialSM(p0, p1, m_reg, mn, al); finishSM(p0, p1, al, l_reg, pa0, pa1, pa2, pa3);
+  int sk = 1, sv = 0;
+#define NEXT3(x) ((x) == 2 ? 0 : (x) + 1)
+#define PREV3(x) ((x) == 0 ? 2 : (x) - 1)
+  for (int j = 0; j < NT - 1; ++j) {
+    BAR_ONLY();
+    SBAR(); __builtin_amdgcn_s_setprio(1);
+    if (VAR != 2 && VAR != 3 && VAR != 5) qkt(p0, p1, K_lds + sk * SHM_K, qr, kb0, kb1, kb2, kb3); else { KEEP16(p0); KEEP16(p1); }
+    if (VAR != 2 && VAR != 3 && VAR != 4) pv_d0(o, vb0 + sv * SHM_V, pa0, pa1, pa2, pa3); else { KEEP16(o[0]); KEEP16(o[1]); KEEP16(o[2]); KEEP16(o[3]); }
+    __builtin_amdgcn_s_setprio(0); SBAR();
+    WAIT_BAR(0);
+    if (j + 3 < NT) DMA_K(j + 3, PREV3(sk));
+    if (j + 2 < NT) DMA_V(j + 2, PREV3(sv));
+    if (VAR != 1 && VAR != 3) { partialSM(p0, p1, m_reg, mn, al); RESC(al); finishSM(p0, p1, al, l_reg, pa0, pa1, pa2, pa3); } else { KEEP16(p0); KEEP16(p1); asm volatile("" : "+v"(pa0), "+v"(pa1), "+v"(pa2), "+v"(pa3)); }
+    sk = NEXT3(sk); sv = NEXT3(sv);
   }
-  SBAR(); qkt(pB0, pB1, K_lds + SHM_K, qr, kb);
-  finishSM(pA0, pA1, alA, l_reg, pa0, pa1, pa2, pa3); SBAR();
-  pv_d0(o, vb0, pa0, pa1, pa2, pa3); partialSM(pB0, pB1, m_reg, mnB, alB);
-  __syncthreads(); RESC(alB);
-  finishSM(pB0, pB1, alB, l_reg, pa0, pa1, pa2, pa3); SBAR();
-  pv_d0(o, vb0 + SHM_V, pa0, pa1, pa2, pa3);
+  BAR_ONLY();
+  SBAR(); pv_d0(o, vb0 + sv * SHM_V, pa0, pa1, pa2, pa3);
+  if (grp == 0) BAR_ONLY();
   if (hi == 0) li_l[r32] = l_reg;
-  __syncthreads();
+  asm volatile("s_waitcnt lgkmcnt(0)\n\ts_barrier" ::: "memory");
   { int t2 = tid; asm volatile("" : "+v"(t2));
   const int wid = t2 >> 6, lane = t2 & 63, r32 = lane & 31, hi = lane >> 5;
   LAS float* li_l = (LAS float*)(lds + OFF_WS) + wid * 64;
@@ -582,17 +615,22 @@
   { const int row = lane >> 1, half = lane & 1; const LAS u32x4* src = (const LAS u32x4*)(stg + row * 128 + half * 64); float s = 0.f;
     bf16_t* orow = Ob + (long)(wid * QBLK + row) * 1024 + half * 64;
 #pragma unroll
-    for (int i = 0; i < 8; ++i) { const u32x4 v = src[i]; *(u32x4*)(orow + i * 8) = v;
+    for (int i = 0; i < 8; ++i) { const u32x4 v = src[i]; if (VAR == 0) *(u32x4*)(orow + i * 8) = v; else asm volatile("" :: "v"(v));
 #pragma unroll
       for (int e = 0; e < 4; ++e) { const float a = __builtin_bit_cast(float, v[e] << 16), b = __builtin_bit_cast(float, v[e] & 0xffff0000u); s += a * a + b * b; } }
     s = add_xor1(s);
-    if (half == 0) ssq[(long)(wid * QBLK + row) * 8] = s; }
+    if (half == 0 && VAR == 0) ssq[(long)(wid * QBLK + row) * 8] = s; if (VAR != 0) asm volatile("" :: "v"(s)); }
   }
-  __syncthreads();
-#undef SLOAD
-#undef SWRITE
-#undef SWAIT
+  asm volatile("s_waitcnt lgkmcnt(0)\n\ts_barrier" ::: "memory");
+#undef GLDS
+#undef DMA_K
+#undef DMA_V
+#undef WAIT_BAR
 #undef RESC
+#undef BAR_ONLY
+#undef KEEP16
+#undef NEXT3
+#undef PREV3
 }
 #undef SBAR
 }
@@ -633,12 +671,12 @@
         constexpr int I_IN = 16 * 26, I_QU = 4 * 36, I_KV = 4 * 48, I_OUT = 16 * 32, I_MI = 16 * 128, I_MO = 64 * 32, I_L = I_IN + I_QU + I_KV + I_OUT + I_MI + I_MO;
         for (int it = gw; it < DEPTH * I_L; it += NGW) {
             const int l = it / I_L; int r = it % I_L; unsigned char* wl = ws + WS_W + (size_t)l * LW;
-            if (r < I_IN) { tr_item(p.in[I_WIN] + (size_t)l * DM * INW, DM, INW, 0, p.in[I_ANG] + l * DM, nullptr, DM, (bf16_t*)(wl + OW_IN), scr, r, lane, 768); continue; } r -= I_IN;
-            if (r < I_QU) { tr_item(p.in[I_WQUP] + (size_t)l * QL * QUPW, QL, QUPW, 0, p.in[I_QAG] + l * QL, nullptr, QL, (bf16_t*)(wl + OW_QUP), scr, r, lane); continue; } r -= I_QU;
-            if (r < I_KV) { tr_item(p.in[I_WKVUP] + (size_t)l * KVL * KVUPW, KVL, KVUPW, 0, p.in[I_KVAG] + l * KVL, nullptr, KVL, (bf16_t*)(wl + OW_KVUP), scr, r, lane); continue; } r -= I_KV;
-            if (r < I_OUT) { tr_item(p.in[I_WOUT] + (size_t)l * DM * DM, DM, DM, FW, p.in[I_AOG] + l * AW, p.in[I_FOG] + l * FW, AW, (bf16_t*)(wl + OW_OUT), scr, r, lane); continue; } r -= I_OUT;
-            if (r < I_MI) { tr_item(p.in[I_WMI] + (size_t)l * DM * FF, DM, FF, 0, p.in[I_MNG] + l * DM, nullptr, DM, (bf16_t*)(wl + OW_MI), scr, r, lane); continue; } r -= I_MI;
-            tr_item(p.in[I_WMO] + (size_t)l * FF * DM, FF, DM, 0, nullptr, nullptr, FF, (bf16_t*)(wl + OW_MO), scr, r, lane);
+            if (r < I_IN) { tr_item(karg_in(I_WIN) + (size_t)l * DM * INW, DM, INW, 0, karg_in(I_ANG) + l * DM, nullptr, DM, (bf16_t*)(wl + OW_IN), scr, r, lane, 768); continue; } r -= I_IN;
+            if (r < I_QU) { tr_item(karg_in(I_WQUP) + (size_t)l * QL * QUPW, QL, QUPW, 0, karg_in(I_QAG) + l * QL, nullptr, QL, (bf16_t*)(wl + OW_QUP), scr, r, lane); continue; } r -= I_QU;
+            if (r < I_KV) { tr_item(karg_in(I_WKVUP) + (size_t)l * KVL * KVUPW, KVL, KVUPW, 0, karg_in(I_KVAG) + l * KVL, nullptr, KVL, (bf16_t*)(wl + OW_KVUP), scr, r, lane); continue; } r -= I_KV;
+            if (r < I_OUT) { tr_item(karg_in(I_WOUT) + (size_t)l * DM * DM, DM, DM, FW, karg_in(I_AOG) + l * AW, karg_in(I_FOG) + l * FW, AW, (bf16_t*)(wl + OW_OUT), scr, r, lane); continue; } r -= I_OUT;
+            if (r < I_MI) { tr_item(karg_in(I_WMI) + (size_t)l * DM * FF, DM, FF, 0, karg_in(I_MNG) + l * DM, nullptr, DM, (bf16_t*)(wl + OW_MI), scr, r, lane); continue; } r -= I_MI;
+            tr_item(karg_in(I_WMO) + (size_t)l * FF * DM, FF, DM, 0, nullptr, nullptr, FF, (bf16_t*)(wl + OW_MO), scr, r, lane);
         }
     }
     {
@@ -665,7 +703,7 @@
             const int l = i / (256 * 512), r = i % (256 * 512), n = r >> 9, k = r & 511, g = n >> 6, d = n & 63, pq = k >> 8, g2 = (k >> 6) & 3, c = k & 63;
             float acc = 0.f;
             if (g2 == g) {
-                const float* wf = p.in[I_WF] + ((size_t)(l * 4 + g) * 64) * 64 + d;
+                const float* wf = karg_in(I_WF) + ((size_t)(l * 4 + g) * 64) * 64 + d;
                 const int sh = pq ? 1536 : 0;
                 for (int c2 = 0; c2 < 64; ++c2) acc += tab[((((c * c2) & 63) * 32) + sh) & 2047] * wf[(size_t)c2 * 64];
                 acc *= pq ? -DFT_NRM : DFT_NRM;
@@ -727,7 +765,7 @@
     unsigned sum, cnt, mine, sp = 0u;
     for (;;) {
         sum = 0u; cnt = 0u; mine = 0u;
-#pragma unroll
+#pragma unroll 1
         for (unsigned j = 0; j < 16; ++j) { const unsigned c = xb_ld(&bar[XB_XCNT(j)]); sum += c; cnt += (c > 0u) ? 1u : 0u; mine = (j == x) ? c : mine; }
         if (sum == G) break;
         __builtin_amdgcn_s_sleep(1);
@@ -797,37 +835,37 @@
             pg8::StaticOrder S;
             if (s == 0 && ((PHM & 1) != 0)) {
                 pg8::Gemm g{BP(WS_XB), (const bf16_t*)(wl + OW_IN), T, INWP, DM}; S.init(T, INWP, G, bid);
-                pg8::EpiIn E{FP(WS_SSQX), BP(WS_UT), BP(WS_CQ), BP(WS_CKV), BP(WS_KPE), FP(WS_SSQCQ), FP(WS_SSQCKV), FP(WS_SSQPE), p.in[I_KNG] + l * QKD, FP(WS_ROPE)};
+                pg8::EpiIn E{ws, karg_in(I_KNG) + l * QKD};
                 pg8::gemm_phase<pg8::EpiIn, pg8::StaticOrder, true, true>(lds, g, S, E, tid);
             } else if (s == 1 && ((PHM & 2) != 0)) {
-                if ((sub & 1) && ((PHM & 64) != 0)) { pg8::Gemm g{BP(WS_F), BP(WS_UT), 4096, 4096, 2048}; S.init(4096, 4096, G, bid); pg8::EpiDft E{BP(WS_PQ)};
+                if ((sub & 1) && ((PHM & 64) != 0)) { pg8::Gemm g{BP(WS_F), BP(WS_UT), 4096, 4096, 2048}; S.init(4096, 4096, G, bid); pg8::EpiDft E{ws};
                     pg8::gemm_phase<pg8::EpiDft, pg8::StaticOrder, true, true>(lds, g, S, E, tid); }
-                if ((sub & 2) && ((PHM & 128) != 0)) { pg8::Gemm g{BP(WS_CQ), (const bf16_t*)(wl + OW_QUP), T, QUPWP, QL}; S.init(T, QUPWP, G, bid); pg8::EpiQ E{FP(WS_SSQCQ), BP(WS_Q)};
+                if ((sub & 2) && ((PHM & 128) != 0)) { pg8::Gemm g{BP(WS_CQ), (const bf16_t*)(wl + OW_QUP), T, QUPWP, QL}; S.init(T, QUPWP, G, bid); pg8::EpiQ E{ws};
                     pg8::gemm_phase<pg8::EpiQ, pg8::StaticOrder, true, true>(lds, g, S, E, tid); }
                 if ((sub & 4) && ((PHM & 512) != 0)) { pg8::Gemm g{BP(WS_CKV), (const bf16_t*)(wl + OW_KVUP), T, KVUPW, KVL}; S.init(T, KVUPW, G, bid);
-                    pg8::EpiKV E{FP(WS_SSQCKV), FP(WS_SSQPE), p.in[I_KNG] + l * QKD, BP(WS_KPE), BP(WS_K), BP(WS_V), (LAS float*)(lds + XCH_OFF)};
+                    pg8::EpiKV E{ws, karg_in(I_KNG) + l * QKD, (LAS float*)(lds + XCH_OFF)};
                     pg8::gemm_phase<pg8::EpiKV, pg8::StaticOrder, true, true>(lds, g, S, E, tid); }
             } else if (s == 2 && ((PHM & 4) != 0)) {
                 if ((sub & 1) && ((PHM & 1024) != 0)) {
                     const int vcu = (G % 8 == 0) ? (bid % 8) * (G / 8) + bid / 8 : bid;
                     for (int ui = vcu; ui < BATCH * NH * 8; ui += G) { const int bh = ui >> 3, qb = ui & 7, b = bh / NH, h = bh - b * NH; const size_t row0 = (size_t)b * SEQ + qb * 256;
-                        att::attn_unit(BP(WS_Q) + row0 * QUPW + h * QKD, BP(WS_K) + (size_t)b * SEQ * QUPW + h * QKD, BP(WS_V) + (size_t)b * SEQ * AW + h * VD, BP(WS_MIX) + row0 * 1024 + h * VD,
-                                       FP(WS_SSQA) + row0 * 8 + h, p.in[I_QNG] + l * QKD, FP(WS_ROPE) + row0 * 64, (LAS char*)lds, tid); }
+                        att::attn_unit<0>(BP(WS_Q) + row0 * QUPW + h * QKD, BP(WS_K) + (size_t)b * SEQ * QUPW + h * QKD, BP(WS_V) + (size_t)b * SEQ * AW + h * VD, BP(WS_MIX) + row0 * 1024 + h * VD,
+                                       FP(WS_SSQA) + row0 * 8 + h, karg_in(I_QNG) + l * QKD, FP(WS_ROPE) + row0 * 64, (LAS char*)lds, tid); }
                 }
                 if ((sub & 2) && ((PHM & 2048) != 0)) { pg8::Gemm g{BP(WS_PQ), (const bf16_t*)(wl + OW_Y), T, 256, 512}; S.init(T, 256, G, bid);
-                    pg8::EpiY E{BP(WS_MIX), (LAS float*)(lds + XCH_OFF)};
+                    pg8::EpiY E{ws, (LAS float*)(lds + XCH_OFF)};
                     pg8::gemm_phase<pg8::EpiY, pg8::StaticOrder, true, true>(lds, g, S, E, tid); }
             } else if (s == 3 && ((PHM & 8) != 0)) {
                 pg8::Gemm g{BP(WS_MIX), (const bf16_t*)(wl + OW_OUT), T, DM, DM}; S.init(T, DM, G, bid);
-                pg8::EpiRes<12> E{l == 0 ? p.x : nullptr, nullptr, BP(WS_XB), FP(WS_SSQX), FP(WS_SSQA), (LAS float*)(lds + XCH_OFF)};
+                pg8::EpiRes<12> E{ws, l == 0 ? p.x : nullptr, nullptr, (LAS float*)(lds + XCH_OFF)};
                 pg8::gemm_phase<pg8::EpiRes<12>, pg8::StaticOrder, true, true>(lds, g, S, E, tid);
             } else if (s == 4 && ((PHM & 16) != 0)) {
                 pg8::Gemm g{BP(WS_XB), (const bf16_t*)(wl + OW_MI), T, FF, DM}; S.init(T, FF, G, bid);
-                pg8::EpiMlpIn E{FP(WS_SSQX), BP(WS_H)};
+                pg8::EpiMlpIn E{ws};
                 pg8::gemm_phase<pg8::EpiMlpIn, pg8::StaticOrder, true, true>(lds, g, S, E, tid);
             } else if ((PHM & 32) != 0) {
                 pg8::Gemm g{BP(WS_H), (const bf16_t*)(wl + OW_MO), T, DM, FF}; S.init(T, DM, G, bid);
-                pg8::EpiRes<0> E{nullptr, l == DEPTH - 1 ? p.out : nullptr, BP(WS_XB), FP(WS_SSQX), nullptr, (LAS float*)(lds + XCH_OFF)};
+                pg8::EpiRes<0> E{ws, nullptr, l == DEPTH - 1 ? p.out : nullptr, (LAS float*)(lds + XCH_OFF)};
                 pg8::gemm_phase<pg8::EpiRes<0>, pg8::StaticOrder, true, true>(lds, g, S, E, tid);
             }
         }
@@ -835,6 +873,18 @@
     }
 }
 
+
+#ifdef ATTN_PROBE
+__global__ void __launch_bounds__(MK_THREADS, 2) attn_probe(Params p) {
+    extern __shared__ __attribute__((aligned(16))) unsigned char lds_raw[];
+    LAS unsigned char* lds = (LAS unsigned char*)lds_raw;
+    unsigned char* ws = p.ws; const int G = gridDim.x, bid = blockIdx.x, tid = threadIdx.x, l = 1;
+    const int vcu = (G % 8 == 0) ? (bid % 8) * (G / 8) + bid / 8 : bid;
+    for (int ui = vcu; ui < BATCH * NH * 8; ui += G) { const int bh = ui >> 3, qb = ui & 7, b = bh / NH, h = bh - b * NH; const size_t row0 = (size_t)b * SEQ + qb * 256;
+        att::attn_unit<ATTN_PROBE>(BP(WS_Q) + row0 * QUPW + h * QKD, BP(WS_K) + (size_t)b * SEQ * QUPW + h * QKD, BP(WS_V) + (size_t)b * SEQ * AW + h * VD, BP(WS_MIX) + row0 * 1024 + h * VD,
+                       FP(WS_SSQA) + row0 * 8 + h, karg_in(I_QNG) + l * QKD, FP(WS_ROPE) + row0 * 64, (LAS char*)lds, tid); }
+}
+#endif
 
 extern "C" void kernel_launch(void* const* d_in, const int* in_sizes, int n_in, void* d_out, int out_size, void* d_ws, size_t ws_size, hipStream_t stream) {
     static int grid = 0;
@@ -842,6 +892,9 @@
         if (n_in != 17 || in_sizes[0] != T * DM || out_size != T * DM || ws_size < WS_END) {
             fprintf(stderr, "kernel_launch: shape/workspace mismatch: n_in %d in0 %d out %d ws %zu (need %zu)\n", n_in, n_in > 0 ? in_sizes[0] : -1, out_size, ws_size, (size_t)WS_END);
             grid = -1; return; }
+#ifdef ATTN_PROBE
+        (void)hipFuncSetAttribute((const void*)attn_probe, hipFuncAttributeMaxDynamicSharedMemorySize, MK_LDS);
+#endif
         if (hipFuncSetAttribute((const void*)mk, hipFuncAttributeMaxDynamicSharedMemorySize, MK_LDS) != hipSuccess) { fprintf(stderr, "kernel_launch: hipFuncSetAttribute failed\n"); grid = -1; return; }
         int dev = 0, cus = 0, per_cu = 0;
         if (hipGetDevice(&dev) != hipSuccess || hipDeviceGetAttribute(&cus, hipDeviceAttributeMultiprocessorCount, dev) != hipSuccess) { fprintf(stderr, "kernel_launch: device query failed\n"); grid = -1; return; }
@@ -855,6 +908,12 @@
     p.out = (float*)d_out; p.ws = (unsigned char*)d_ws; p.ph_lo = 0; p.ph_hi = N_PHASES; p.sub = 7; p.pad = 0;
     if (hipMemsetAsync((char*)d_ws + WS_CTL, 0, CTL_ZERO_BYTES, stream) != hipSuccess) { fprintf(stderr, "kernel_launch: hipMemsetAsync failed\n"); return; }
     hipLaunchKernelGGL(mk, dim3(grid), dim3(MK_THREADS), MK_LDS, stream, p);
+#ifdef ATTN_PROBE
+    hipLaunchKernelGGL(attn_probe, dim3(grid), dim3(MK_THREADS), MK_LDS, stream, p);
+#endif
+#ifdef PHASE_PROBE
+    { Params q = p; q.ph_lo = PHASE_PROBE; q.ph_hi = PHASE_PROBE + 1; q.sub = PHASE_PROBE_SUB; hipLaunchKernelGGL(mk, dim3(grid), dim3(MK_THREADS), MK_LDS, stream, q); }
+#endif
     const hipError_t le = hipPeekAtLastError();
     if (le != hipSuccess) fprintf(stderr, "kernel_launch: launch failed: %s (grid %d)\n", hipGetErrorName(le), grid);
 }
```

Result: faster. 2.273 ms (-3.4%).
